# Performance work log

Measured on AMD Instinct MI355X. Metric: run time of the kernel, lower is better.

The kernel has to match this reference:

```python
"""Two-layer interleaved hybrid trunk for a diffusion / flow-matching generator over latent tokens.

A context sequence is an un-noised prefix that shares every layer weight with the latent tokens.
Layer i uses token mixer (i mod 2): 0 -> bidirectional RG-LRU (Griffin/Hawk recurrent block),
1 -> bidirectional gated DeltaNet (Qwen3-Next style, chunked). The gated DeltaNet layer scans the latent
grid in column-major order. Every layer is a macaron sandwich: half-step SwiGLU FFN, token mixer,
half-step SwiGLU FFN. Each sub-layer is pre-RMSNorm with adaLN shift/scale/gate taken from SiLU(c)
(latent) or SiLU(c_ctx) (context). Context tokens read only context tokens; latent recurrent scans
start from the final context state of the same direction.

Inputs:  x (BATCH, SEQ, D_MODEL), c (BATCH, D_MODEL), ctx (BATCH, CTX_LEN, D_MODEL), c_ctx (D_MODEL,)
         plus per-layer weights (see setup_inputs).
Output:  latent stream (BATCH, SEQ, D_MODEL) after the final RMSNorm.
"""
import jax, jax.numpy as jnp
from jax import lax
import numpy as np

D_MODEL = 1024
BATCH = 4
SEQ = 4096
DEPTH = 2

GRID_W = 64
CTX_LEN = 256
N_MIXERS = 2
D_FF = 2816
NORM_EPS = 1e-6
CONV_W = 4
CONV_LEFT = CONV_W // 2
D_RNN = 1024
LRU_HEADS = 4
LRU_BW = D_RNN // LRU_HEADS
LRU_C = 8.0
DN_HEADS = 8
DN_DK = 128
DN_DV = 128
DN_CHUNK = 64
DN_QK = DN_HEADS * DN_DK
DN_VW = DN_HEADS * DN_DV
DN_QKV = 2 * DN_QK + DN_VW
DN_PROJ = DN_QKV + DN_VW + 4 * DN_HEADS


F32 = jnp.float32


def rms_norm(x, g):
    xf = x.astype(F32)
    y = xf * lax.rsqrt(jnp.mean(xf * xf, axis=-1, keepdims=True) + NORM_EPS)
    return (y * g.astype(F32)).astype(x.dtype)


def l2norm(x):
    xf = x.astype(F32)
    return xf * lax.rsqrt(jnp.sum(xf * xf, axis=-1, keepdims=True) + NORM_EPS)


def adaln(x, g, m):
    return rms_norm(x, g) * (1.0 + m[:, 1]) + m[:, 0]


def swiglu(h, w_in, w_out):
    gu = h @ w_in
    return (jax.nn.silu(gu[..., :D_FF]) * gu[..., D_FF:]) @ w_out


def centred_conv(u, w, b=None):
    t = u.shape[1]
    up = jnp.pad(u, ((0, 0), (CONV_LEFT, CONV_W - 1 - CONV_LEFT), (0, 0)))
    out = up[:, 0:t] * w[0]
    for j in range(1, CONV_W):
        out = out + up[:, j:j + t] * w[j]
    if b is not None:
        out = out + b
    return out


def to_col_major(h, rows):
    b, s, d = h.shape
    return h.reshape(b, rows, GRID_W, d).transpose(0, 2, 1, 3).reshape(b, s, d)


def from_col_major(h, rows):
    b, s, d = h.shape
    return h.reshape(b, GRID_W, rows, d).transpose(0, 2, 1, 3).reshape(b, s, d)


def linear_scan(a, b, h0):
    b = b.at[:, 0].add(a[:, 0] * h0)

    def combine(l, r):
        return (l[0] * r[0], r[0] * l[1] + r[1])

    _, h = lax.associative_scan(combine, (a, b), axis=1)
    return h


def lru_dir_gates(u, w_gate, b_gate, lam):
    bsz, t, _ = u.shape
    gates = jnp.einsum('bthi,ghij->gbthj', u.reshape(bsz, t, LRU_HEADS, LRU_BW), w_gate)
    gates = jax.nn.sigmoid((gates.reshape(2, bsz, t, D_RNN) + b_gate[:, None, None, :]).astype(F32))
    log_a = -LRU_C * gates[0] * jax.nn.softplus(-lam.astype(F32))
    a = jnp.exp(log_a)
    bterm = jnp.sqrt(-jnp.expm1(2.0 * log_a)) * gates[1] * u.astype(F32)
    return a, bterm


def lru_bidir(u, w_gate, b_gate, lam, h0_f, h0_b):
    a_f, b_f = lru_dir_gates(u, w_gate[0], b_gate[0], lam[0])
    h_f = linear_scan(a_f, b_f, h0_f)
    a_b, b_b = lru_dir_gates(jnp.flip(u, 1), w_gate[1], b_gate[1], lam[1])
    h_b_rev = linear_scan(a_b, b_b, h0_b)
    return h_f + jnp.flip(h_b_rev, 1), h_f[:, -1], h_b_rev[:, -1]


def rglru_mixer(h_lat, h_ctx, w_in, conv_w, conv_b, w_gate, b_gate, lam, w_out, ctx_out):
    def branch_in(h):
        p = h @ w_in
        return p[..., :D_RNN], centred_conv(p[..., D_RNN:], conv_w, conv_b)

    def readout(y, r):
        return (jax.nn.gelu(y.astype(F32)) * r) @ w_out

    y_c, u_c = branch_in(h_ctx)
    h0 = jnp.zeros((h_ctx.shape[0], D_RNN), F32)
    r_c, s_f, s_b = lru_bidir(u_c, w_gate, b_gate, lam, h0, h0)
    y_l, u_l = branch_in(h_lat)
    r_l, _, _ = lru_bidir(u_l, w_gate, b_gate, lam, s_f, s_b)
    out = readout(y_l, r_l).astype(h_lat.dtype)
    out_c = readout(y_c, r_c).astype(h_ctx.dtype) if ctx_out else None
    return out, out_c


def chunk_gated_delta(q, k, v, g, beta, s0):
    bsz, t, h, _ = q.shape
    dv = v.shape[-1]
    c = DN_CHUNK
    n = t // c

    def chunks(a):
        a = a.reshape((bsz, n, c, h) + a.shape[3:])
        return jnp.moveaxis(jnp.moveaxis(a, 1, 0), 3, 2)

    q, k, v = (chunks(a.astype(F32)) for a in (q, k, v))
    g = chunks(g.astype(F32))
    beta = chunks(beta.astype(F32))
    g_cum = jnp.cumsum(g, axis=-1)
    idx = jnp.arange(c)
    incl = idx[:, None] >= idx[None, :]
    strict = idx[:, None] > idx[None, :]
    decay = jnp.exp(jnp.where(incl, g_cum[..., :, None] - g_cum[..., None, :], -jnp.inf))
    kb = k * beta[..., None]
    a_mat = jnp.where(strict, jnp.einsum('nbhcd,nbhed->nbhce', kb, k) * decay, 0.0) + jnp.eye(c, dtype=F32)
    rhs = jnp.concatenate([v * beta[..., None], kb * jnp.exp(g_cum)[..., None]], axis=-1)
    sol = lax.linalg.triangular_solve(a_mat, rhs, left_side=True, lower=True, unit_diagonal=True)
    u, w = sol[..., :dv], sol[..., dv:]
    qk = jnp.einsum('nbhcd,nbhed->nbhce', q, k) * decay
    q_dec = q * jnp.exp(g_cum)[..., None]
    k_dec = k * jnp.exp(g_cum[..., -1:] - g_cum)[..., None]
    g_tot = jnp.exp(g_cum[..., -1])

    def step(s, inp):
        qk_c, qd_c, kd_c, u_c, w_c, gt_c = inp
        v_new = u_c - jnp.einsum('bhcd,bhde->bhce', w_c, s)
        o = jnp.einsum('bhcd,bhde->bhce', qd_c, s) + jnp.einsum('bhce,bhef->bhcf', qk_c, v_new)
        s = s * gt_c[..., None, None] + jnp.einsum('bhcd,bhce->bhde', kd_c, v_new)
        return s, o

    s_fin, o = lax.scan(step, s0, (qk, q_dec, k_dec, u, w, g_tot))
    o = o.transpose(1, 0, 3, 2, 4).reshape(bsz, t, h, dv)
    return o, s_fin


def dn_inputs(h, w_in, conv_w, a_log, dt_bias):
    bsz, t, _ = h.shape
    proj = h @ w_in
    qkv = jax.nn.silu(centred_conv(proj[..., :DN_QKV], conv_w))
    q = l2norm(qkv[..., :DN_QK].reshape(bsz, t, DN_HEADS, DN_DK)) * (DN_DK ** -0.5)
    k = l2norm(qkv[..., DN_QK:2 * DN_QK].reshape(bsz, t, DN_HEADS, DN_DK))
    v = qkv[..., 2 * DN_QK:].reshape(bsz, t, DN_HEADS, DN_DV).astype(F32)
    z = proj[..., DN_QKV:DN_QKV + DN_VW].reshape(bsz, t, DN_HEADS, DN_DV)
    ab = proj[..., DN_QKV + DN_VW:].astype(F32).reshape(bsz, t, 2, 2, DN_HEADS)
    g = -jnp.exp(a_log.astype(F32)) * jax.nn.softplus(ab[:, :, 0] + dt_bias.astype(F32))
    beta = jax.nn.sigmoid(ab[:, :, 1])
    return q, k, v, z, g, beta


def dn_bidir(q, k, v, g, beta, s0_f, s0_b):
    o_f, s_f = chunk_gated_delta(q, k, v, g[:, :, 0], beta[:, :, 0], s0_f)
    fl = lambda a: jnp.flip(a, 1)
    o_b, s_b = chunk_gated_delta(fl(q), fl(k), fl(v), fl(g[:, :, 1]), fl(beta[:, :, 1]), s0_b)
    return o_f + fl(o_b), s_f, s_b


def deltanet_mixer(h_lat, h_ctx, w_in, conv_w, a_log, dt_bias, g_norm, w_out, ctx_out):
    def readout(o, z):
        y = rms_norm(o, g_norm) * jax.nn.silu(z.astype(F32))
        return y.reshape(o.shape[0], o.shape[1], DN_VW) @ w_out

    qc, kc, vc, zc, gc, bc = dn_inputs(h_ctx, w_in, conv_w, a_log, dt_bias)
    s0 = jnp.zeros((h_ctx.shape[0], DN_HEADS, DN_DK, DN_DV), F32)
    oc, s_f, s_b = dn_bidir(qc, kc, vc, gc, bc, s0, s0)
    q, k, v, z, g, beta = dn_inputs(h_lat, w_in, conv_w, a_log, dt_bias)
    o, _, _ = dn_bidir(q, k, v, g, beta, s_f, s_b)
    out = readout(o, z).astype(h_lat.dtype)
    out_c = readout(oc, zc).astype(h_ctx.dtype) if ctx_out else None
    return out, out_c


def setup_inputs(seed: int = 0) -> dict:
    key = jax.random.key(seed)
    ks = jax.random.split(key, 24)
    n_a = (DEPTH + 1) // 2
    n_b = DEPTH // 2
    nrm = lambda k, shape, fan_in, gain=1.0: gain * jax.random.normal(k, shape, F32) * (fan_in ** -0.5)
    a_base = jax.random.uniform(ks[13], (n_a, 2, D_RNN), F32, 0.9, 0.999) ** (1.0 / LRU_C)
    dt = jnp.exp(jax.random.uniform(ks[17], (n_b, 2, DN_HEADS), F32, np.log(1e-3), np.log(1e-1)))
    return {
        "x": jax.random.normal(ks[0], (BATCH, SEQ, D_MODEL), F32),
        "c": jax.random.normal(ks[1], (BATCH, D_MODEL), F32),
        "ctx": jax.random.normal(ks[2], (BATCH, CTX_LEN, D_MODEL), F32),
        "c_ctx": jax.random.normal(ks[3], (D_MODEL,), F32),
        "w_ada": nrm(ks[4], (DEPTH, D_MODEL, 9 * D_MODEL), D_MODEL, 0.5),
        "b_ada": 0.02 * jax.random.normal(ks[5], (DEPTH, 9 * D_MODEL), F32),
        "g_sub": 1.0 + 0.05 * jax.random.normal(ks[6], (DEPTH, 3, D_MODEL), F32),
        "ffn_w_in": nrm(ks[7], (DEPTH, 2, D_MODEL, 2 * D_FF), D_MODEL),
        "ffn_w_out": nrm(ks[8], (DEPTH, 2, D_FF, D_MODEL), D_FF),
        "lru_w_in": nrm(ks[9], (n_a, D_MODEL, 2 * D_RNN), D_MODEL),
        "lru_conv_w": nrm(ks[10], (n_a, CONV_W, D_RNN), CONV_W),
        "lru_conv_b": 0.02 * jax.random.normal(ks[11], (n_a, D_RNN), F32),
        "lru_w_gate": nrm(ks[12], (n_a, 2, 2, LRU_HEADS, LRU_BW, LRU_BW), LRU_BW),
        "lru_b_gate": 0.02 * jax.random.normal(ks[14], (n_a, 2, 2, D_RNN), F32),
        "lru_lambda": jnp.log(a_base) - jnp.log1p(-a_base),
        "lru_w_out": nrm(ks[15], (n_a, D_RNN, D_MODEL), D_RNN),
        "dn_w_in": nrm(ks[16], (n_b, D_MODEL, DN_PROJ), D_MODEL),
        "dn_conv_w": nrm(ks[18], (n_b, CONV_W, DN_QKV), CONV_W),
        "dn_a_log": jnp.log(jax.random.uniform(ks[19], (n_b, 2, DN_HEADS), F32, 1.0, 16.0)),
        "dn_dt_bias": dt + jnp.log(-jnp.expm1(-dt)),
        "dn_g_norm": 1.0 + 0.05 * jax.random.normal(ks[20], (n_b, DN_DV), F32),
        "dn_w_out": nrm(ks[21], (n_b, DN_VW, D_MODEL), DN_VW),
        "g_final": 1.0 + 0.05 * jax.random.normal(ks[22], (D_MODEL,), F32),
    }


def reference(x, c, ctx, c_ctx, w_ada, b_ada, g_sub, ffn_w_in, ffn_w_out,
              lru_w_in, lru_conv_w, lru_conv_b, lru_w_gate, lru_b_gate, lru_lambda, lru_w_out,
              dn_w_in, dn_conv_w, dn_a_log, dn_dt_bias, dn_g_norm, dn_w_out, g_final):
    bsz, seq, d = x.shape
    rows = seq // GRID_W
    c_silu = jax.nn.silu(c)
    cc_silu = jax.nn.silu(c_ctx)[None]
    xc = ctx
    for i in range(DEPTH):
        last = i == DEPTH - 1
        j = i // N_MIXERS
        m = (c_silu @ w_ada[i] + b_ada[i]).reshape(bsz, 3, 3, 1, d)
        mc = (cc_silu @ w_ada[i] + b_ada[i]).reshape(1, 3, 3, 1, d)
        x = x + 0.5 * m[:, 0, 2] * swiglu(adaln(x, g_sub[i, 0], m[:, 0]), ffn_w_in[i, 0], ffn_w_out[i, 0])
        xc = xc + 0.5 * mc[:, 0, 2] * swiglu(adaln(xc, g_sub[i, 0], mc[:, 0]), ffn_w_in[i, 0], ffn_w_out[i, 0])
        h = adaln(x, g_sub[i, 1], m[:, 1])
        hc = adaln(xc, g_sub[i, 1], mc[:, 1])
        if i % N_MIXERS == 0:
            o, oc = rglru_mixer(h, hc, lru_w_in[j], lru_conv_w[j], lru_conv_b[j], lru_w_gate[j],
                                lru_b_gate[j], lru_lambda[j], lru_w_out[j], not last)
        else:
            o, oc = deltanet_mixer(to_col_major(h, rows), hc, dn_w_in[j], dn_conv_w[j], dn_a_log[j],
                                   dn_dt_bias[j], dn_g_norm[j], dn_w_out[j], not last)
            o = from_col_major(o, rows)
        x = x + m[:, 1, 2] * o
        x = x + 0.5 * m[:, 2, 2] * swiglu(adaln(x, g_sub[i, 2], m[:, 2]), ffn_w_in[i, 1], ffn_w_out[i, 1])
        if not last:
            xc = xc + mc[:, 1, 2] * oc
            xc = xc + 0.5 * mc[:, 2, 2] * swiglu(adaln(xc, g_sub[i, 2], mc[:, 2]), ffn_w_in[i, 1], ffn_w_out[i, 1])
    return rms_norm(x, g_final)
```

## Files before the change

### kernel.hip

```cpp
#include <hip/hip_runtime.h>
#include <cstdio>
#include <cstdint>

#ifndef MK_PER_PHASE
#define MK_PER_PHASE 0
#endif

#define LAS __attribute__((address_space(3)))
typedef unsigned short bf16_t;
typedef short bf16x8 __attribute__((ext_vector_type(8)));
typedef float f32x4 __attribute__((ext_vector_type(4)));
typedef float f32x2 __attribute__((ext_vector_type(2)));
typedef unsigned u32x4 __attribute__((ext_vector_type(4)));
typedef unsigned u32x2 __attribute__((ext_vector_type(2)));

constexpr int D = 1024, NB = 4, SEQ = 4096, CTXL = 256, DFF = 2816;
constexpr int ML = NB * SEQ, MC = NB * CTXL, MT = ML + MC;
constexpr int NQ = MT / 64;
constexpr int MODL = 5 * 9 * D;
constexpr int DNP = 4128, DNPP = 4352;
constexpr float EPS = 1e-6f;

constexpr size_t MiB = 1u << 20;
constexpr size_t WS_CTL = 0, CTL_ZERO_BYTES = 2 * MiB;
constexpr size_t WS_MOD = 1 * MiB;
constexpr size_t WS_W1 = 2 * MiB, W1_SZ = (size_t)2 * DFF * D * 2;
constexpr size_t WS_W2 = 46 * MiB, W2_SZ = (size_t)D * DFF * 2;
constexpr size_t WS_WLIN = 68 * MiB, WS_WLG = 72 * MiB, WS_WLO = 74 * MiB, WS_WDIN = 76 * MiB, WS_WDO = 85 * MiB;
constexpr size_t WS_SP8 = 84 * MiB + 768 * 1024;
constexpr size_t WS_XC = 87 * MiB;
constexpr size_t WS_XN = 91 * MiB;
constexpr size_t WS_H = 125 * MiB;
constexpr size_t WS_Y = 125 * MiB, WS_UP = 159 * MiB, WS_U = 193 * MiB, WS_AGGA = 227 * MiB, WS_AGGB = 230 * MiB, WS_CARRY = 233 * MiB;
constexpr size_t WS_Z = 13 * MiB;
constexpr size_t WS_GC = 48 * MiB;
constexpr size_t WS_HALO = 53 * MiB;
constexpr size_t WS_O = 91 * MiB;
constexpr size_t WS_QKV = 155 * MiB;
constexpr size_t WS_VC = 257 * MiB;
constexpr size_t WS_T = 291 * MiB, WS_P = 317 * MiB;
constexpr size_t WS_AB = 343 * MiB, WS_END = 346 * MiB;
constexpr size_t WS_RO2 = WS_QKV;
static_assert(WS_W1 + 4 * W1_SZ <= WS_W2 && WS_W2 + 4 * W2_SZ <= WS_WLIN && WS_WDIN + (size_t)DNPP * D * 2 <= WS_WDO, "weights map");
static_assert(WS_XN + (size_t)MT * D * 2 <= WS_H && WS_H + (size_t)MT * DFF * 2 <= WS_AGGA, "activation map");
static_assert(WS_Z >= WS_W1 + W1_SZ && WS_Z + (size_t)MT * D * 2 <= WS_GC && WS_GC + (size_t)4352 * 1024 <= WS_HALO && WS_HALO + (size_t)NQ * 3 * 3072 * 2 <= WS_W2 + 3 * W2_SZ, "DeltaNet records over dead weights");
static_assert(WS_O + (size_t)ML * D * 4 <= WS_QKV && WS_QKV + (size_t)MT * 3072 * 2 <= WS_VC && WS_VC + (size_t)2176 * 16384 <= WS_T && WS_T + (size_t)4352 * 6144 <= WS_P && WS_P + (size_t)4352 * 6144 <= WS_AB && WS_AB + (size_t)MT * 32 * 4 <= WS_END, "DeltaNet map");
constexpr int CW_BAR = 4096;

constexpr int RING_BYTES = 131072, LDSCTL_OFF = RING_BYTES, MISC_OFF = LDSCTL_OFF + 320, LDS_BYTES = 147456;
constexpr int NWAVES = 8;

#define RLX_AGENT __ATOMIC_RELAXED, __HIP_MEMORY_SCOPE_AGENT
#define LDS_WAIT() asm volatile("s_waitcnt lgkmcnt(0)" ::: "memory")
__device__ __forceinline__ unsigned f2bf(float f) { unsigned u = __builtin_bit_cast(unsigned, f); return (u + 0x7fffu + ((u >> 16) & 1u)) >> 16; }
__device__ __forceinline__ unsigned pk2(float lo, float hi) { return f2bf(lo) | (f2bf(hi) << 16); }
__device__ __forceinline__ float bflo(unsigned w) { return __builtin_bit_cast(float, w << 16); }
__device__ __forceinline__ float bfhi(unsigned w) { return __builtin_bit_cast(float, w & 0xffff0000u); }
__device__ __forceinline__ float sigmoidf_(float x) { return 1.0f / (1.0f + expf(-x)); }
__device__ __forceinline__ float siluf_(float x) { return x / (1.0f + expf(-x)); }
__device__ __forceinline__ float softplusf_(float x) { return fmaxf(x, 0.f) + log1pf(expf(-fabsf(x))); }
__device__ __forceinline__ float fexp_(float x) { return __builtin_amdgcn_exp2f(x * 1.4426950408889634f); }
__device__ __forceinline__ float fsigmoid_(float x) { return __builtin_amdgcn_rcpf(1.0f + fexp_(-x)); }
__device__ __forceinline__ float fgelu_tanh(float x) { const float z = 0.7978845608028654f * (x + 0.044715f * x * x * x); const float t = 1.0f - 2.0f * __builtin_amdgcn_rcpf(1.0f + fexp_(2.0f * z)); return 0.5f * x * (1.0f + t); }
__device__ __forceinline__ float gelu_tanh(float x) { const float t = tanhf(0.7978845608028654f * (x + 0.044715f * x * x * x)); return 0.5f * x * (1.0f + t); }
__device__ __forceinline__ float wave_sum(float v) {
#pragma unroll
    for (int o = 1; o < 64; o <<= 1) v += __shfl_xor(v, o);
    return v;
}

namespace pg8 {
constexpr int BM = 256, BK = 64, HALF = 128, HTB = HALF * BK * 2, STAGE_BYTES = 8 * HTB, NXCD = 8, WGM = 8;
__host__ __device__ __forceinline__ int lds_byte(int r, int c) { const int st = (r >> 4) * 2 + (c >> 5), rr = r & 15, cc = c & 31, ob = rr * 64 + cc * 2; return st * 1024 + (ob ^ (((ob >> 9) & 1) << 5)); }
__host__ __device__ __forceinline__ void stage_rc(int b, int& R, int& C) { const int st = b / 1024, sb = b % 1024, swz = sb ^ (((sb >> 9) & 1) << 5); R = (st >> 1) * 16 + swz / 64; C = (st & 1) * 32 + (swz % 64) / 2; }
__host__ __device__ __forceinline__ int perm32(int rho) { const int n = rho >> 4, i = rho & 15; return 8 * (i >> 2) + 4 * n + (i & 3); }

struct Unit { int pm, pn, r; };
struct Gemm { const bf16_t* A; const bf16_t* Bt; int M, N, K, lda, hdiv; };

struct StaticOrder {
    int nM, nN, nwg, G, c, rep;
    __host__ __device__ void init(int M, int N, int G_, int c_, int rep_ = 1) { nM = M / BM; nN = N / BM; nwg = nM * nN; G = G_; c = c_; rep = rep_; }
    __host__ __device__ bool next(int i, Unit& u) const {
        const int nc = c < nwg ? (nwg - c + G - 1) / G : 0;
        if (i >= nc * rep) return false;
        u.r = i / nc; const long L = (long)(i % nc) * G + c;
        int wgid = (int)L; { const int q = nwg / NXCD, r = nwg % NXCD, xcd = wgid % NXCD, off = wgid / NXCD; wgid = (xcd < r ? xcd * (q + 1) : r * (q + 1) + (xcd - r) * q) + off; }
        const int nig = WGM * nN, gid = wgid / nig, fm = gid * WGM, gsz = (nM - fm) < WGM ? (nM - fm) : WGM;
        u.pm = fm + ((wgid % nig) % gsz); u.pn = (wgid % nig) / gsz; return true;
    }
    __device__ __forceinline__ void a_ready(const Unit&) const {}
    __device__ __forceinline__ void done(const Unit&) const {}
};

__device__ __forceinline__ unsigned cvt_pk_bf16(float lo, float hi) { unsigned r; asm volatile("v_cvt_pk_bf16_f32 %0, %1, %2" : "=v"(r) : "v"(lo), "v"(hi)); return r; }

template <class Epi, class Sched, bool ALIGN_EPI = true, bool SP2 = true>
__device__ __forceinline__ void gemm_phase(LAS unsigned char* lds, const Gemm g, const Sched& S, const Epi& E) {
    const int tid = threadIdx.x, wid = __builtin_amdgcn_readfirstlane(tid >> 6), lane = tid & 63, wr = wid >> 2, wc = wid & 3, fr = lane & 15, fq = lane >> 4;
    const int K = g.K, nt = K / BK, lda = g.lda;
    unsigned voffA[2], voffB[2];
#pragma unroll
    for (int i = 0; i < 2; ++i) { int R, C; stage_rc(tid * 16 + i * 8192, R, C); const int Rb = Epi::PERM ? ((R & ~31) + perm32(R & 31)) : R;
        voffA[i] = (unsigned)(R * lda + C) * 2u; voffB[i] = (unsigned)(Rb * K + C) * 2u; }
    const size_t kstep = (size_t)(BK * 2);
    const size_t hstepA = (size_t)HALF * lda * 2, hstepB = (size_t)HALF * K * 2;
    const size_t tstepA = 2 * hstepA, tstepB = 2 * hstepB;
    const unsigned ldsw = (unsigned)wid * 1024u;
    const int aoff = lds_byte(wr * 64 + fr, fq * 8), boff = lds_byte(wc * 32 + fr, fq * 8);
#define PG8_SA(b, h) (((b) * 2 + (h)) * HTB)
#define PG8_SB(b, h) ((4 + (b) * 2 + (h)) * HTB)
#define PG8_STAGE(bufoff, gbase, voff) do { _Pragma("unroll") for (int _i = 0; _i < 2; ++_i) \
        __builtin_amdgcn_global_load_lds((const unsigned*)((const char*)(gbase) + (voff)[_i]), (LAS unsigned*)(lds + (bufoff) + ldsw + _i * 8192), 16, 0, 0); } while (0)
#define PG8_LDA(dst, b, h) do { _Pragma("unroll") for (int m = 0; m < 4; ++m) _Pragma("unroll") for (int k = 0; k < 2; ++k) dst[m][k] = *(const LAS bf16x8*)(lds + PG8_SA(b, h) + aoff + m * 2048 + k * 1024); } while (0)
#define PG8_LDB(dst, b, h) do { _Pragma("unroll") for (int n = 0; n < 2; ++n) _Pragma("unroll") for (int k = 0; k < 2; ++k) dst[n][k] = *(const LAS bf16x8*)(lds + PG8_SB(b, h) + boff + n * 2048 + k * 1024); } while (0)
#define PG8_MMA(ai, bj, At, Bt) do { __builtin_amdgcn_s_setprio(1); _Pragma("unroll") for (int m = 0; m < 4; ++m) _Pragma("unroll") for (int n = 0; n < 2; ++n) _Pragma("unroll") for (int k = 0; k < 2; ++k) \
        acc[ai][bj][m][n] = __builtin_amdgcn_mfma_f32_16x16x32_bf16(Bt[n][k], At[m][k], acc[ai][bj][m][n], 0, 0, 0); __builtin_amdgcn_s_setprio(0); } while (0)
#define PG8_WAIT_V(n) asm volatile("s_waitcnt vmcnt(" #n ")" ::: "memory")
#define PG8_WAIT_L(n) asm volatile("s_waitcnt lgkmcnt(" #n ")" ::: "memory")
#define PG8_BAR __builtin_amdgcn_s_barrier()
#define PG8_SCHED __builtin_amdgcn_sched_barrier(0)
#define PG8_ABASE(u) ((const char*)g.A + (size_t)(u).pm * tstepA + (g.hdiv ? (size_t)((u).pn / g.hdiv) * (size_t)K * 2 : (size_t)0))
    Unit cur, nxt; int ui = 0;
    if (!S.next(0, cur)) return;
    f32x4 acc[2][2][4][2];
#pragma unroll
    for (int a = 0; a < 2; ++a)
#pragma unroll
        for (int b = 0; b < 2; ++b)
#pragma unroll
            for (int m = 0; m < 4; ++m)
#pragma unroll
                for (int n = 0; n < 2; ++n) acc[a][b][m][n] = (f32x4){0.f, 0.f, 0.f, 0.f};
    bf16x8 At[4][2], B0[2][2], B1[2][2];
    const char* cA = PG8_ABASE(cur); const char* cB = (const char*)g.Bt + (size_t)cur.pn * tstepB;
    S.a_ready(cur);
    if constexpr (SP2) {
        PG8_STAGE(PG8_SB(0, 0), cB, voffB); PG8_STAGE(PG8_SB(0, 1), cB + hstepB, voffB); PG8_STAGE(PG8_SA(0, 0), cA, voffA); PG8_STAGE(PG8_SA(0, 1), cA + hstepA, voffA);
        if (wr == 1) PG8_BAR;
        PG8_WAIT_V(2); PG8_BAR;
        PG8_STAGE(PG8_SB(1, 0), cB + kstep, voffB); PG8_STAGE(PG8_SA(1, 0), cA + kstep, voffA); PG8_STAGE(PG8_SB(1, 1), cB + hstepB + kstep, voffB);
        PG8_WAIT_V(6); PG8_BAR;
    } else {
        PG8_STAGE(PG8_SB(0, 0), cB, voffB); PG8_STAGE(PG8_SA(0, 0), cA, voffA); PG8_STAGE(PG8_SB(0, 1), cB + hstepB, voffB); PG8_STAGE(PG8_SA(0, 1), cA + hstepA, voffA);
        if (wr == 1) PG8_BAR;
        PG8_WAIT_V(4); PG8_BAR;
        PG8_STAGE(PG8_SB(1, 0), cB + kstep, voffB); PG8_STAGE(PG8_SA(1, 0), cA + kstep, voffA); PG8_STAGE(PG8_SB(1, 1), cB + hstepB + kstep, voffB);
        PG8_WAIT_V(6); PG8_BAR;
    }
    for (;;) {
        const bool has_next = S.next(ui + 1, nxt);
        const char* nA = has_next ? PG8_ABASE(nxt) : cA; const char* nB = has_next ? (const char*)g.Bt + (size_t)nxt.pn * tstepB : cB;
        for (int t = 0; t < nt; t += 2) {
            const bool last = (t == nt - 2);
            const char* a1 = cA + (size_t)(t + 1) * kstep;
            const char* a2 = last ? nA : cA + (size_t)(t + 2) * kstep; const char* b2 = last ? nB : cB + (size_t)(t + 2) * kstep;
            const char* a3 = a2 + kstep; const char* b3 = b2 + kstep;
            if (last && has_next) S.a_ready(nxt);
            if constexpr (SP2) {
            PG8_LDB(B0, 0, 0); PG8_LDB(B1, 0, 1); PG8_SCHED; PG8_LDA(At, 0, 0); PG8_STAGE(PG8_SA(1, 1), a1 + hstepA, voffA);
            PG8_WAIT_V(8); PG8_WAIT_L(0); PG8_BAR; PG8_MMA(0, 0, At, B0); PG8_MMA(0, 1, At, B1); PG8_BAR; PG8_SCHED;
            PG8_LDA(At, 0, 1); PG8_STAGE(PG8_SB(0, 0), b2, voffB); PG8_STAGE(PG8_SB(0, 1), b2 + hstepB, voffB); PG8_STAGE(PG8_SA(0, 0), a2, voffA);
            PG8_WAIT_V(8); PG8_WAIT_L(0); PG8_BAR; PG8_MMA(1, 0, At, B0); PG8_MMA(1, 1, At, B1); PG8_BAR; PG8_SCHED;
            PG8_LDB(B0, 1, 0); PG8_LDB(B1, 1, 1); PG8_SCHED; PG8_LDA(At, 1, 0); PG8_STAGE(PG8_SA(0, 1), a2 + hstepA, voffA);
            PG8_WAIT_V(8); PG8_WAIT_L(0); PG8_BAR; PG8_MMA(0, 0, At, B0); PG8_MMA(0, 1, At, B1); PG8_BAR; PG8_SCHED;
            PG8_LDA(At, 1, 1); PG8_STAGE(PG8_SB(1, 0), b3, voffB); PG8_STAGE(PG8_SB(1, 1), b3 + hstepB, voffB); PG8_STAGE(PG8_SA(1, 0), a3, voffA);
            PG8_WAIT_V(8); PG8_WAIT_L(0); PG8_BAR; PG8_MMA(1, 0, At, B0); PG8_MMA(1, 1, At, B1); PG8_BAR; PG8_SCHED;
            } else {
            PG8_LDB(B0, 0, 0); PG8_SCHED; PG8_LDA(At, 0, 0); PG8_STAGE(PG8_SA(1, 1), a1 + hstepA, voffA);
            PG8_WAIT_L(8); PG8_BAR; PG8_WAIT_L(0); PG8_MMA(0, 0, At, B0); PG8_BAR; PG8_SCHED;
            PG8_LDB(B1, 0, 1); PG8_STAGE(PG8_SB(0, 0), b2, voffB);
            PG8_BAR; PG8_WAIT_L(0); PG8_MMA(0, 1, At, B1); PG8_BAR;
            PG8_LDA(At, 0, 1); PG8_STAGE(PG8_SA(0, 0), a2, voffA);
            PG8_BAR; PG8_WAIT_L(0); PG8_MMA(1, 0, At, B0); PG8_BAR; PG8_SCHED;
            PG8_STAGE(PG8_SB(0, 1), b2 + hstepB, voffB);
            PG8_WAIT_V(6); PG8_BAR; PG8_MMA(1, 1, At, B1); PG8_BAR;
            PG8_LDB(B0, 1, 0); PG8_SCHED; PG8_LDA(At, 1, 0); PG8_STAGE(PG8_SA(0, 1), a2 + hstepA, voffA);
            PG8_WAIT_L(8); PG8_BAR; PG8_WAIT_L(0); PG8_MMA(0, 0, At, B0); PG8_BAR; PG8_SCHED;
            PG8_LDB(B1, 1, 1); PG8_STAGE(PG8_SB(1, 0), b3, voffB);
            PG8_BAR; PG8_WAIT_L(0); PG8_MMA(0, 1, At, B1); PG8_BAR;
            PG8_LDA(At, 1, 1); PG8_STAGE(PG8_SA(1, 0), a3, voffA);
            PG8_BAR; PG8_WAIT_L(0); PG8_MMA(1, 0, At, B0); PG8_BAR; PG8_SCHED;
            PG8_STAGE(PG8_SB(1, 1), b3 + hstepB, voffB);
            PG8_WAIT_V(6); PG8_BAR; PG8_MMA(1, 1, At, B1); PG8_BAR;
            }
        }
        if constexpr (ALIGN_EPI) { if (wr == 0) PG8_BAR; }
        E(acc, cur, wr, wc, fr, fq); S.done(cur);
        if (!has_next) break;
#pragma unroll
        for (int a = 0; a < 2; ++a)
#pragma unroll
            for (int b = 0; b < 2; ++b)
#pragma unroll
                for (int m = 0; m < 4; ++m)
#pragma unroll
                    for (int n = 0; n < 2; ++n) acc[a][b][m][n] = (f32x4){0.f, 0.f, 0.f, 0.f};
        cur = nxt; cA = nA; cB = nB; ++ui;
        if constexpr (ALIGN_EPI) { if (wr == 1) PG8_BAR; }
    }
    PG8_WAIT_V(0);
    if constexpr (!ALIGN_EPI) { if (wr == 0) PG8_BAR; }
    PG8_BAR;
#undef PG8_SA
#undef PG8_SB
#undef PG8_STAGE
#undef PG8_LDA
#undef PG8_LDB
#undef PG8_MMA
#undef PG8_WAIT_V
#undef PG8_WAIT_L
#undef PG8_BAR
#undef PG8_SCHED
#undef PG8_ABASE
}

struct EpiBf16 {
    static constexpr bool PERM = true;
    bf16_t* O; int ldc; int split_cols; size_t split_stride;
    __device__ __forceinline__ void operator()(const f32x4 (&acc)[2][2][4][2], const Unit& u, int wr, int wc, int fr, int fq) const {
        const int row0 = u.pm * BM + wr * 64 + fr; int colt = u.pn * BM; bf16_t* base = O;
        if (split_cols) { const int t = colt / split_cols; base += (size_t)t * split_stride; colt -= t * split_cols; }
        const int col0 = colt + wc * 32 + 8 * fq;
#pragma unroll
        for (int ai = 0; ai < 2; ++ai)
#pragma unroll
            for (int m = 0; m < 4; ++m) { bf16_t* rowp = base + (size_t)(row0 + ai * HALF + m * 16) * ldc + col0;
#pragma unroll
                for (int bj = 0; bj < 2; ++bj) { const f32x4 v0 = acc[ai][bj][m][0], v1 = acc[ai][bj][m][1];
                    u32x4 w; w.x = cvt_pk_bf16(v0[0], v0[1]); w.y = cvt_pk_bf16(v0[2], v0[3]); w.z = cvt_pk_bf16(v1[0], v1[1]); w.w = cvt_pk_bf16(v1[2], v1[3]);
                    *(u32x4*)(rowp + bj * HALF) = w; } }
    }
};
struct EpiSwiglu {
    static constexpr bool PERM = false;
    bf16_t* Hout;
    __device__ __forceinline__ void operator()(const f32x4 (&acc)[2][2][4][2], const Unit& u, int wr, int wc, int fr, int fq) const {
        const int row0 = u.pm * BM + wr * 64 + fr, col0 = u.pn * 128 + wc * 16 + 4 * fq;
#pragma unroll
        for (int ai = 0; ai < 2; ++ai)
#pragma unroll
            for (int m = 0; m < 4; ++m) { bf16_t* rowp = Hout + (size_t)(row0 + ai * HALF + m * 16) * DFF + col0;
#pragma unroll
                for (int bj = 0; bj < 2; ++bj) { const f32x4 gt = acc[ai][bj][m][0], up = acc[ai][bj][m][1]; float h[4];
#pragma unroll
                    for (int i = 0; i < 4; ++i) h[i] = gt[i] / (1.0f + __expf(-gt[i])) * up[i];
                    u32x2 w; w.x = cvt_pk_bf16(h[0], h[1]); w.y = cvt_pk_bf16(h[2], h[3]);
                    *(u32x2*)(rowp + bj * 64) = w; } }
    }
};
struct EpiResid {
    static constexpr bool PERM = false;
    const float* base_lat; const float* base_ctx; float* out_lat; float* out_ctx; const float* gate; float gs;
    __device__ __forceinline__ void operator()(const f32x4 (&acc)[2][2][4][2], const Unit& u, int wr, int wc, int fr, int fq) const {
        const bool lat = u.pm < ML / BM; const int set = lat ? (u.pm >> 4) : 4;
        const float* bp = lat ? base_lat + (size_t)u.pm * BM * D : base_ctx + (size_t)(u.pm - ML / BM) * BM * D;
        float* op = lat ? out_lat + (size_t)u.pm * BM * D : out_ctx + (size_t)(u.pm - ML / BM) * BM * D;
        const int col0 = u.pn * BM + wc * 32 + 4 * fq;
        f32x4 gv[2][2];
#pragma unroll
        for (int bj = 0; bj < 2; ++bj)
#pragma unroll
            for (int n = 0; n < 2; ++n) gv[bj][n] = *(const f32x4*)(gate + (size_t)set * 9 * D + col0 + bj * HALF + n * 16) * (u.r ? 0.f : gs);
#pragma unroll
        for (int ai = 0; ai < 2; ++ai)
#pragma unroll
            for (int m = 0; m < 4; ++m) { const size_t off = (size_t)(wr * 64 + fr + ai * HALF + m * 16) * D + col0;
#pragma unroll
                for (int bj = 0; bj < 2; ++bj)
#pragma unroll
                    for (int n = 0; n < 2; ++n) { const f32x4 bs = *(const f32x4*)(bp + off + bj * HALF + n * 16); *(f32x4*)(op + off + bj * HALF + n * 16) = bs + gv[bj][n] * acc[ai][bj][m][n]; }
                if (m & 1) asm volatile("" ::: "memory"); }
    }
};
struct EpiDnIn {
    static constexpr bool PERM = true;
    bf16_t* QKVP; bf16_t* Z; float* AB; bf16_t* HALO;
    __device__ __forceinline__ void operator()(const f32x4 (&acc)[2][2][4][2], const Unit& u, int wr, int wc, int fr, int fq) const {
#pragma unroll
        for (int ai = 0; ai < 2; ++ai)
#pragma unroll
            for (int m = 0; m < 4; ++m) {
                const int r = u.pm * BM + ai * HALF + wr * 64 + m * 16 + fr; int sr = r;
                if (r < ML) { const int s = r & (SEQ - 1); sr = (r & ~(SEQ - 1)) + ((s & 63) << 6) + (s >> 6); }
                if (u.pn < 16) {
                    bf16_t* rowp = (u.pn < 12) ? QKVP + (size_t)sr * 3072 + u.pn * BM : Z + (size_t)sr * D + (u.pn - 12) * BM;
                    rowp += wc * 32 + 8 * fq;
#pragma unroll
                    for (int bj = 0; bj < 2; ++bj) { const f32x4 v0 = acc[ai][bj][m][0], v1 = acc[ai][bj][m][1];
                        u32x4 w; w.x = cvt_pk_bf16(v0[0], v0[1]); w.y = cvt_pk_bf16(v0[2], v0[3]); w.z = cvt_pk_bf16(v1[0], v1[1]); w.w = cvt_pk_bf16(v1[2], v1[3]);
                        *(u32x4*)(rowp + bj * HALF) = w;
                        if (u.pn < 12) { const int p63 = sr & 63; if (p63 == 0 || p63 >= 62) *(u32x4*)(HALO + ((size_t)(sr >> 6) * 3 + (p63 == 0 ? 0 : p63 - 61)) * 3072 + u.pn * BM + wc * 32 + 8 * fq + bj * HALF) = w; } }
                } else if (wc == 0) {
                    float* rowp = AB + (size_t)sr * 32 + 8 * fq;
                    *(f32x4*)(rowp) = acc[ai][0][m][0]; *(f32x4*)(rowp + 4) = acc[ai][0][m][1];
                }
            }
    }
};
template <int PASS> struct EpiGates {
    static constexpr bool PERM = false;
    const bf16_t* U; const bf16_t* Y; bf16_t* RO; const float* bgate; const float* lam; float* agga; float* aggb; const float* carry;
    __device__ __forceinline__ void operator()(const f32x4 (&acc)[2][2][4][2], const Unit& u, int wr, int wc, int fr, int fq) const {
        const int ch0 = (u.pn >> 2) * 256 + (u.pn & 3) * 64 + wc * 16 + fq * 4;
#pragma unroll
        for (int ai = 0; ai < 2; ++ai) {
            const int q = u.pm * 4 + ai * 2 + wr;
            f32x4 hsum[4];
#pragma unroll
            for (int dir = 0; dir < 2; ++dir) {
                const f32x4 br = *(const f32x4*)(bgate + (dir * 2 + 0) * D + ch0), bi = *(const f32x4*)(bgate + (dir * 2 + 1) * D + ch0);
                const f32x4 sp8 = *(const f32x4*)(lam + dir * D + ch0);
                const size_t qo = ((size_t)dir * NQ + q) * D + ch0;
                f32x4 hin, Ac = {1.f, 1.f, 1.f, 1.f};
                if (PASS == 0) hin = (f32x4){0.f, 0.f, 0.f, 0.f}; else hin = *(const f32x4*)(carry + qo);
#pragma unroll
                for (int mm = 0; mm < 4; ++mm) {
                    const int m = dir == 0 ? mm : 3 - mm;
                    const u32x2 w = *(const u32x2*)(U + (size_t)(q * 64 + m * 16 + fr) * D + ch0);
                    const f32x4 uv = {bflo(w.x), bfhi(w.x), bflo(w.y), bfhi(w.y)};
                    const f32x4 pr = acc[ai][dir][m][0] + br, pi = acc[ai][dir][m][1] + bi;
                    f32x4 a, b;
#pragma unroll
                    for (int i = 0; i < 4; ++i) { const float rg = fsigmoid_(pr[i]), ig = fsigmoid_(pi[i]); const float la = -sp8[i] * rg;
                        a[i] = fexp_(la); b[i] = __builtin_amdgcn_sqrtf(fmaxf(1.0f - a[i] * a[i], 0.f)) * ig * uv[i]; }
#pragma unroll
                    for (int d = 1; d < 16; d <<= 1) {
                        f32x4 ap, bp; bool ok;
                        if (dir == 0) { ok = fr >= d;
#pragma unroll
                            for (int i = 0; i < 4; ++i) { ap[i] = __shfl_up(a[i], d, 16); bp[i] = __shfl_up(b[i], d, 16); } }
                        else { ok = fr + d < 16;
#pragma unroll
                            for (int i = 0; i < 4; ++i) { ap[i] = __shfl_down(a[i], d, 16); bp[i] = __shfl_down(b[i], d, 16); } }
                        if (ok) { b = a * bp + b; a = a * ap; }
                    }
                    f32x4 at, bt;
#pragma unroll
                    for (int i = 0; i < 4; ++i) { at[i] = __shfl(a[i], dir == 0 ? 15 : 0, 16); bt[i] = __shfl(b[i], dir == 0 ? 15 : 0, 16); }
                    if (PASS == 1) { const f32x4 h = a * hin + b; if (dir == 0) hsum[m] = h; else hsum[m] = hsum[m] + h; }
                    hin = at * hin + bt; Ac = Ac * at;
                    asm volatile("" ::: "memory");
                }
                if (PASS == 0) { if (fr == 0) { *(f32x4*)(agga + qo) = Ac; *(f32x4*)(aggb + qo) = hin; } }
            }
            if (PASS == 1) {
#pragma unroll
                for (int m = 0; m < 4; ++m) { const size_t off = (size_t)(q * 64 + m * 16 + fr) * D + ch0; const u32x2 w = *(const u32x2*)(Y + off);
                    const float y0 = bflo(w.x), y1 = bfhi(w.x), y2 = bflo(w.y), y3 = bfhi(w.y);
                    u32x2 o; o.x = cvt_pk_bf16(fgelu_tanh(y0) * hsum[m][0], fgelu_tanh(y1) * hsum[m][1]); o.y = cvt_pk_bf16(fgelu_tanh(y2) * hsum[m][2], fgelu_tanh(y3) * hsum[m][3]);
                    *(u32x2*)(RO + off) = o; }
            }
        }
    }
};
}

#define XB_TMO      128
#define XB_XCNT(j)  (256  + 64 * (j))
#define XB_XSUB(j)  (1280 + 64 * (j))
#define XB_XGEN(j)  (2304 + 64 * (j))
#define XB_TOP      3328
#define XB_TOPGEN   3392
#define XCD_BAR_WORDS 3456
#define XB_SPIN_CAP (1u << 18)
__device__ __forceinline__ unsigned xb_ld(unsigned* p)              { return __hip_atomic_load(p, __ATOMIC_RELAXED, __HIP_MEMORY_SCOPE_AGENT); }
__device__ __forceinline__ unsigned xb_add(unsigned* p, unsigned v) { return __hip_atomic_fetch_add(p, v, __ATOMIC_RELAXED, __HIP_MEMORY_SCOPE_AGENT); }
__device__ __forceinline__ unsigned xb_xcc_id() { return (unsigned)__builtin_amdgcn_s_getreg((3 << 11) | 20) & 0xFu; }
#define XB_SPIN(cond, bar) do { unsigned _sp = 0; while (cond) { __builtin_amdgcn_s_sleep(1); \
    if ((++_sp & 255u) == 0u) { if (xb_ld(&(bar)[XB_TMO])) break; if (_sp > XB_SPIN_CAP) { atomicAdd(&(bar)[XB_TMO], 1u); break; } } } } while (0)
struct XcdBarrier { unsigned* bar; unsigned x; volatile LAS unsigned* st; };
__device__ __forceinline__ XcdBarrier xcd_barrier_post(unsigned* bar, volatile LAS unsigned* st) {
    XcdBarrier b; b.bar = bar; b.x = xb_xcc_id(); b.st = st;
    if (threadIdx.x == 0) (void)xb_add(&bar[XB_XCNT(b.x)], 1u);
    return b;
}
__device__ __forceinline__ void xcd_barrier_complete(unsigned* bar, unsigned x, unsigned& nloc, unsigned& nx) {
    const unsigned G = gridDim.x * gridDim.y * gridDim.z;
    unsigned sum, cnt, mine, sp = 0u;
    for (;;) {
        sum = 0u; cnt = 0u; mine = 0u;
#pragma unroll
        for (unsigned j = 0; j < 16; ++j) { const unsigned c = xb_ld(&bar[XB_XCNT(j)]); sum += c; cnt += (c > 0u) ? 1u : 0u; mine = (j == x) ? c : mine; }
        if (sum == G) break;
        __builtin_amdgcn_s_sleep(1);
        if ((++sp & 255u) == 0u) { if (xb_ld(&bar[XB_TMO])) break; if (sp > XB_SPIN_CAP) { atomicAdd(&bar[XB_TMO], 1u); break; } }
    }
    nloc = mine > 0u ? mine : 1u; nx = cnt > 0u ? cnt : 1u;
}
__device__ __forceinline__ void xcd_barrier(const XcdBarrier& b) {
    asm volatile("s_waitcnt vmcnt(0)" ::: "memory");
    __syncthreads();
    if (threadIdx.x == 0) {
        unsigned* bar = b.bar;
        __builtin_amdgcn_s_waitcnt(0);
        unsigned nloc = b.st[0], nx = b.st[1];
        if (nloc == 0u) { xcd_barrier_complete(bar, b.x, nloc, nx); b.st[0] = nloc; b.st[1] = nx; }
        const unsigned old = xb_add(&bar[XB_XSUB(b.x)], 1u);
        const unsigned gen = old / nloc;
        if (old + 1u == (gen + 1u) * nloc) {
            __builtin_amdgcn_fence(__ATOMIC_RELEASE, "agent");
            asm volatile("s_waitcnt vmcnt(0)" ::: "memory");
            const unsigned og = xb_add(&bar[XB_TOP], 1u);
            const unsigned tg = og / nx;
            if (og + 1u == (tg + 1u) * nx) xb_add(&bar[XB_TOPGEN], 1u);
            else XB_SPIN(xb_ld(&bar[XB_TOPGEN]) == tg, bar);
            __builtin_amdgcn_fence(__ATOMIC_ACQUIRE, "agent");
            xb_add(&bar[XB_XGEN(b.x)], 1u);
            asm volatile("s_waitcnt vmcnt(0)" ::: "memory");
        } else {
            XB_SPIN(xb_ld(&bar[XB_XGEN(b.x)]) == gen, bar);
            __builtin_amdgcn_fence(__ATOMIC_ACQUIRE, "agent");
            asm volatile("s_waitcnt vmcnt(0)" ::: "memory");
        }
    }
    __syncthreads();
}

struct Args { const float* in[23]; float* out; unsigned char* ws; int ph_lo, ph_hi; };
struct Frame { LAS unsigned char* lds; int tid, lane, wave, vcu, G; };

struct MapId { __device__ __forceinline__ int operator()(int s) const { return s; } };
struct MapW1 { __device__ __forceinline__ int operator()(int s) const { const int n = s >= DFF ? 1 : 0, hid = s - n * DFF, rem = hid & 127; return (hid >> 7) * 256 + (rem >> 6) * 128 + ((rem >> 4) & 3) * 32 + n * 16 + (rem & 15); } };
struct MapWG { int dir, gate; __device__ __forceinline__ int operator()(int ch) const { return (ch >> 6) * 256 + dir * 128 + ((ch >> 4) & 3) * 32 + gate * 16 + (ch & 15); } };
template <class RowMap>
__device__ __forceinline__ void transpose_item(const float* src, int ld, int item, int nblk, bf16_t* dst, int Kd, LAS float* scr, int lane, const RowMap rm) {
    const int kb = item / nblk, nb = item % nblk, k0 = 64 * kb, n0 = 32 * nb;
#pragma unroll 8
    for (int i = 0; i < 32; ++i) { const int kk = 2 * i + (lane >> 5); scr[kk * 33 + (lane & 31)] = src[(size_t)(k0 + kk) * ld + n0 + (lane & 31)]; }
    LDS_WAIT(); asm volatile("" ::: "memory");
    const int c = lane & 7;
#pragma unroll
    for (int j = 0; j < 4; ++j) { const int n = (lane >> 3) + 8 * j; const LAS float* s = scr + (8 * c) * 33 + n;
        u32x4 o; o.x = pk2(s[0 * 33], s[1 * 33]); o.y = pk2(s[2 * 33], s[3 * 33]); o.z = pk2(s[4 * 33], s[5 * 33]); o.w = pk2(s[6 * 33], s[7 * 33]);
        *(u32x4*)(dst + (size_t)rm(n0 + n) * Kd + k0 + 8 * c) = o; }
    LDS_WAIT(); asm volatile("" ::: "memory");
}

__device__ __forceinline__ void p_prologue(const Frame& F, const Args& a) {
    unsigned char* ws = a.ws;
    LAS float* scr = (LAS float*)(F.lds + F.wave * 16384);
    const int gw = F.vcu * NWAVES + F.wave, NGW = F.G * NWAVES;
    constexpr int I_W1 = (D / 64) * (2 * DFF / 32), I_W2 = (DFF / 64) * (D / 32), I_LIN = (D / 64) * (2048 / 32), I_LG = (256 / 64) * (256 / 32), I_SQ = (D / 64) * (D / 32), I_DIN = (D / 64) * (DNP / 32);
    constexpr int NITEMS = 4 * I_W1 + 4 * I_W2 + I_LIN + 16 * I_LG + I_SQ + I_DIN + I_SQ;
    for (int it = gw; it < NITEMS; it += NGW) {
        int r = it;
        if (r < 4 * I_W1) { const int w = r / I_W1; transpose_item(a.in[7] + (size_t)w * D * 2 * DFF, 2 * DFF, r % I_W1, 2 * DFF / 32, (bf16_t*)(ws + WS_W1 + ((w + 1) & 3) * W1_SZ), D, scr, F.lane, MapW1()); continue; } r -= 4 * I_W1;
        if (r < 4 * I_W2) { const int w = r / I_W2; transpose_item(a.in[8] + (size_t)w * DFF * D, D, r % I_W2, D / 32, (bf16_t*)(ws + WS_W2 + w * W2_SZ), DFF, scr, F.lane, MapId()); continue; } r -= 4 * I_W2;
        if (r < I_LIN) { transpose_item(a.in[9], 2048, r, 2048 / 32, (bf16_t*)(ws + WS_WLIN), D, scr, F.lane, MapId()); continue; } r -= I_LIN;
        if (r < 16 * I_LG) { const int j = r / I_LG, dir = j >> 3, gate = (j >> 2) & 1, head = j & 3;
            transpose_item(a.in[12] + (size_t)j * 256 * 256, 256, r % I_LG, 256 / 32, (bf16_t*)(ws + WS_WLG) + (size_t)head * 1024 * 256, 256, scr, F.lane, MapWG{dir, gate}); continue; } r -= 16 * I_LG;
        if (r < I_SQ) { transpose_item(a.in[15], D, r, D / 32, (bf16_t*)(ws + WS_WLO), D, scr, F.lane, MapId()); continue; } r -= I_SQ;
        if (r < I_DIN) { transpose_item(a.in[16], DNP, r, DNP / 32, (bf16_t*)(ws + WS_WDIN), D, scr, F.lane, MapId()); continue; } r -= I_DIN;
        transpose_item(a.in[21], D, r, D / 32, (bf16_t*)(ws + WS_WDO), D, scr, F.lane, MapId());
    }
    const size_t gt = (size_t)F.vcu * (NWAVES * 64) + F.tid, GT = (size_t)F.G * NWAVES * 64;
    { u32x4* p = (u32x4*)(ws + WS_WDIN + (size_t)DNP * D * 2); const size_t n = (size_t)(DNPP - DNP) * D * 2 / 16; for (size_t i = gt; i < n; i += GT) p[i] = (u32x4){0u, 0u, 0u, 0u}; }
    if (gt < 2 * D) ((float*)(ws + WS_SP8))[gt] = 8.0f * softplusf_(-a.in[14][gt]);
    float* MOD = (float*)(ws + WS_MOD);
    for (int it = F.vcu; it < 2 * 18 * 32; it += F.G) {
        const int l = it / (18 * 32), rem = it % (18 * 32), cb = rem >> 5, kc = rem & 31, col = cb * 512 + F.tid;
        const float* w = a.in[4] + (size_t)l * D * 9 * D + (size_t)(kc * 32) * 9 * D + col;
        float s[5] = {0.f, 0.f, 0.f, 0.f, 0.f};
#pragma unroll 4
        for (int k = 0; k < 32; ++k) { const float wv = w[(size_t)k * 9 * D]; const int kk = kc * 32 + k;
#pragma unroll
            for (int st = 0; st < 5; ++st) { const float cv = st < 4 ? a.in[1][st * D + kk] : a.in[3][kk]; s[st] += siluf_(cv) * wv; } }
        const float bias = kc == 0 ? a.in[5][l * 9 * D + col] : 0.f;
#pragma unroll
        for (int st = 0; st < 5; ++st) atomicAdd(MOD + (size_t)l * MODL + st * 9 * D + col, s[st] + bias);
    }
}

__device__ __forceinline__ void p_norm(const Frame& F, const float* xl, const float* xc, int nrows, const float* g, const float* mod, bf16_t* XN) {
    const int gw = F.vcu * NWAVES + F.wave, NGW = F.G * NWAVES;
    for (int r = gw; r < nrows; r += NGW) {
        const float* src = r < ML ? xl + (size_t)r * D : xc + (size_t)(r - ML) * D; const int set = r < ML ? (r >> 12) : 4;
        const f32x4* x4 = (const f32x4*)src + F.lane; const f32x4* g4 = (const f32x4*)g + F.lane;
        const f32x4* sh4 = (const f32x4*)(mod + (size_t)set * 9 * D) + F.lane; const f32x4* sc4 = (const f32x4*)(mod + (size_t)set * 9 * D + D) + F.lane;
        f32x4 v[4]; float ss = 0.f;
#pragma unroll
        for (int j = 0; j < 4; ++j) { v[j] = x4[64 * j]; ss += (v[j].x * v[j].x + v[j].y * v[j].y) + (v[j].z * v[j].z + v[j].w * v[j].w); }
        const float rstd = 1.0f / sqrtf(wave_sum(ss) * (1.0f / D) + EPS);
        u32x2* o8 = (u32x2*)(XN + (size_t)r * D) + F.lane;
#pragma unroll
        for (int j = 0; j < 4; ++j) { const f32x4 y = v[j] * rstd * g4[64 * j] * (sc4[64 * j] + 1.0f) + sh4[64 * j]; u32x2 w; w.x = pk2(y.x, y.y); w.y = pk2(y.z, y.w); o8[64 * j] = w; }
    }
}
__device__ __forceinline__ void p_final(const Frame& F, float* x, const float* g) {
    const int gw = F.vcu * NWAVES + F.wave, NGW = F.G * NWAVES;
    for (int r = gw; r < ML; r += NGW) {
        f32x4* x4 = (f32x4*)(x + (size_t)r * D) + F.lane; const f32x4* g4 = (const f32x4*)g + F.lane;
        f32x4 v[4]; float ss = 0.f;
#pragma unroll
        for (int j = 0; j < 4; ++j) { v[j] = x4[64 * j]; ss += (v[j].x * v[j].x + v[j].y * v[j].y) + (v[j].z * v[j].z + v[j].w * v[j].w); }
        const float rstd = 1.0f / sqrtf(wave_sum(ss) * (1.0f / D) + EPS);
#pragma unroll
        for (int j = 0; j < 4; ++j) x4[64 * j] = v[j] * rstd * g4[64 * j];
    }
}
__device__ __forceinline__ void p_lru_conv(const Frame& F, const bf16_t* UP, const float* cw, const float* cb, bf16_t* U) {
    const size_t gt = (size_t)F.vcu * (NWAVES * 64) + F.tid, GT = (size_t)F.G * NWAVES * 64;
    for (size_t idx = gt; idx < (size_t)MT * 128; idx += GT) {
        const int r = (int)(idx >> 7), c8 = (int)(idx & 127) * 8;
        int pos, len; if (r < ML) { pos = r & (SEQ - 1); len = SEQ; } else { pos = (r - ML) & (CTXL - 1); len = CTXL; }
        float o[8];
#pragma unroll
        for (int i = 0; i < 8; ++i) o[i] = cb[c8 + i];
#pragma unroll
        for (int j = 0; j < 4; ++j) { const int p = pos + j - 2; if (p < 0 || p >= len) continue;
            const u32x4 w = *(const u32x4*)(UP + (size_t)(r + j - 2) * D + c8); const float* cwj = cw + j * D + c8;
            o[0] += bflo(w.x) * cwj[0]; o[1] += bfhi(w.x) * cwj[1]; o[2] += bflo(w.y) * cwj[2]; o[3] += bfhi(w.y) * cwj[3];
            o[4] += bflo(w.z) * cwj[4]; o[5] += bfhi(w.z) * cwj[5]; o[6] += bflo(w.w) * cwj[6]; o[7] += bfhi(w.w) * cwj[7]; }
        u32x4 ov; ov.x = pk2(o[0], o[1]); ov.y = pk2(o[2], o[3]); ov.z = pk2(o[4], o[5]); ov.w = pk2(o[6], o[7]);
        *(u32x4*)(U + (size_t)r * D + c8) = ov;
    }
}
__device__ __forceinline__ void p_lru_carry(const Frame& F, const float* agga, const float* aggb, float* carry) {
    const int idx = F.vcu * (NWAVES * 64) + F.tid;
    if (idx >= NB * 2 * D) return;
    const int ch = idx & (D - 1), dir = (idx >> 10) & 1, b = idx >> 11;
    float st = 0.f;
    for (int n = 0; n < 68; ++n) {
        int q; if (n < 4) q = 256 + 4 * b + (dir == 0 ? n : 3 - n); else q = 64 * b + (dir == 0 ? n - 4 : 63 - (n - 4));
        const size_t o = ((size_t)dir * NQ + q) * D + ch;
        carry[o] = st; st = agga[o] * st + aggb[o];
    }
}
typedef float f32x16 __attribute__((ext_vector_type(16)));
__device__ __forceinline__ int kperm(int s, int hh, int j) { return 16 * s + 8 * (j >> 2) + 4 * hh + (j & 3); }
__device__ __forceinline__ int crow(int reg, int hh) { return (reg & 3) + 8 * (reg >> 2) + 4 * hh; }
__device__ __forceinline__ size_t dn_frag_off(int q, int h, int seg, int f, int l) {
    return ((size_t)(64 * q + 4 * f + (l >> 4)) * 3072 + seg * 1024 + h * 128) * 2 + (size_t)(l & 15) * 16;
}
__device__ __forceinline__ bf16x8 pack8(const f32x16& v, int s) {
    u32x4 w; w.x = pg8::cvt_pk_bf16(v[8 * s + 0], v[8 * s + 1]); w.y = pg8::cvt_pk_bf16(v[8 * s + 2], v[8 * s + 3]); w.z = pg8::cvt_pk_bf16(v[8 * s + 4], v[8 * s + 5]); w.w = pg8::cvt_pk_bf16(v[8 * s + 6], v[8 * s + 7]);
    return __builtin_bit_cast(bf16x8, w);
}
#define MFMA32(a, b, c) __builtin_amdgcn_mfma_f32_32x32x16_bf16((a), (b), (c), 0, 0, 0)

constexpr int PL_KS = 0, PL_QS = 17408, PL_VS = 34816, PL_AP = 0, PL_KK = 52224, PL_QK = 68864, PL_TS = 85504, PL_GC = 103936, PL_BETA = 104448, PL_G = 104960;
__device__ __forceinline__ void p_dn_prep(const Frame& F, unsigned char* ws, const float* cw, const float* a_log, const float* dt_bias) {
    bf16_t* QKV = (bf16_t*)(ws + WS_QKV); const bf16_t* HALO = (const bf16_t*)(ws + WS_HALO); const float* AB = (const float*)(ws + WS_AB);
    const int tid = F.tid, lane = F.lane, wave = F.wave;
    { const size_t gt = (size_t)F.vcu * (NWAVES * 64) + tid, GT = (size_t)F.G * NWAVES * 64; u32x4* p = (u32x4*)(ws + WS_O); const size_t n = (size_t)ML * D * 4 / 16; for (size_t i = gt; i < n; i += GT) p[i] = (u32x4){0u, 0u, 0u, 0u}; }
    LAS bf16_t* Ks = (LAS bf16_t*)(F.lds + PL_KS); LAS bf16_t* Qs = (LAS bf16_t*)(F.lds + PL_QS); LAS bf16_t* Vs = (LAS bf16_t*)(F.lds + PL_VS);
    LAS float* Ap = (LAS float*)(F.lds + PL_AP); LAS float* KKs = (LAS float*)(F.lds + PL_KK); LAS float* QKs = (LAS float*)(F.lds + PL_QK);
    LAS bf16_t* Ts = (LAS bf16_t*)(F.lds + PL_TS); LAS float* gcb = (LAS float*)(F.lds + PL_GC); LAS float* betab = (LAS float*)(F.lds + PL_BETA); LAS float* Gs = (LAS float*)(F.lds + PL_G);
    for (int it = F.vcu; it < NQ * 8; it += F.G) {
        const int q = it >> 3, h = it & 7;
        int cpos, nch; if (q < 256) { cpos = q & 63; nch = 64; } else { cpos = (q - 256) & 3; nch = 4; }
#ifndef PREP_SKIP
#define PREP_SKIP 0
#endif
        if (!(PREP_SKIP & 1)) {
            const int tok = tid >> 3, c0 = (tid & 7) * 16;
#pragma unroll
            for (int seg = 0; seg < 3; ++seg) {
                float x[16];
#pragma unroll
                for (int i = 0; i < 16; ++i) x[i] = 0.f;
#pragma unroll
                for (int j = 0; j < 4; ++j) {
                    const int tt = tok + j - 2; const bf16_t* rp = nullptr;
                    if (tt >= 0 && tt < 64) rp = QKV + (size_t)(64 * q + tt) * 3072;
                    else if (tt < 0) { if (cpos > 0) rp = HALO + ((size_t)(q - 1) * 3 + (tt + 3)) * 3072; }
                    else { if (cpos + 1 < nch) rp = HALO + ((size_t)(q + 1) * 3 + 0) * 3072; }
                    if (rp) { const u32x4 w0 = *(const u32x4*)(rp + seg * 1024 + h * 128 + c0), w1 = *(const u32x4*)(rp + seg * 1024 + h * 128 + c0 + 8);
                        const float* cwj = cw + j * 3072 + seg * 1024 + h * 128 + c0;
                        x[0] += bflo(w0.x) * cwj[0]; x[1] += bfhi(w0.x) * cwj[1]; x[2] += bflo(w0.y) * cwj[2]; x[3] += bfhi(w0.y) * cwj[3];
                        x[4] += bflo(w0.z) * cwj[4]; x[5] += bfhi(w0.z) * cwj[5]; x[6] += bflo(w0.w) * cwj[6]; x[7] += bfhi(w0.w) * cwj[7];
                        x[8] += bflo(w1.x) * cwj[8]; x[9] += bfhi(w1.x) * cwj[9]; x[10] += bflo(w1.y) * cwj[10]; x[11] += bfhi(w1.y) * cwj[11];
                        x[12] += bflo(w1.z) * cwj[12]; x[13] += bfhi(w1.z) * cwj[13]; x[14] += bflo(w1.w) * cwj[14]; x[15] += bfhi(w1.w) * cwj[15]; }
                }
                float ss = 0.f;
#pragma unroll
                for (int i = 0; i < 16; ++i) { x[i] = siluf_(x[i]); ss += x[i] * x[i]; }
                float sc = 1.0f;
                if (seg < 2) { ss += __shfl_xor(ss, 1); ss += __shfl_xor(ss, 2); ss += __shfl_xor(ss, 4); sc = (seg == 0 ? 0.08838834764831845f : 1.0f) / sqrtf(ss + EPS); }
                u32x4 o0, o1;
                o0.x = pk2(x[0] * sc, x[1] * sc); o0.y = pk2(x[2] * sc, x[3] * sc); o0.z = pk2(x[4] * sc, x[5] * sc); o0.w = pk2(x[6] * sc, x[7] * sc);
                o1.x = pk2(x[8] * sc, x[9] * sc); o1.y = pk2(x[10] * sc, x[11] * sc); o1.z = pk2(x[12] * sc, x[13] * sc); o1.w = pk2(x[14] * sc, x[15] * sc);
                LAS bf16_t* dst = (seg == 0 ? Qs : (seg == 1 ? Ks : Vs)) + tok * 136 + c0;
                *(LAS u32x4*)dst = o0; *(LAS u32x4*)(dst + 8) = o1;
            }
            if (tid < 128) {
                const int dir = tid >> 6, n = tid & 63; const float* abr = AB + (size_t)(64 * q + n) * 32;
                const float g = -expf(a_log[dir * 8 + h]) * softplusf_(abr[dir * 8 + h] + dt_bias[dir * 8 + h]);
                const float bet = sigmoidf_(abr[16 + dir * 8 + h]);
                float c = g;
#pragma unroll
                for (int d = 1; d < 64; d <<= 1) { const float o = dir == 0 ? __shfl_up(c, d, 64) : __shfl_down(c, d, 64); if (dir == 0 ? (n >= d) : (n + d < 64)) c += o; }
                gcb[dir * 64 + n] = c; betab[dir * 64 + n] = bet;
                if (n == (dir == 0 ? 63 : 0)) Gs[dir] = c;
            }
        }
        __syncthreads();
        if (!(PREP_SKIP & 2)) {
            const int r = lane & 31, hh = lane >> 5, mi = (wave >> 1) & 1, mj = wave & 1;
            const LAS bf16_t* Xa = (wave < 4 ? Ks : Qs) + (32 * mi + r) * 136 + 8 * hh; const LAS bf16_t* Xb = Ks + (32 * mj + r) * 136 + 8 * hh;
            f32x16 acc;
#pragma unroll
            for (int i = 0; i < 16; ++i) acc[i] = 0.f;
#pragma unroll
            for (int ks = 0; ks < 8; ++ks) { const bf16x8 a = *(const LAS bf16x8*)(Xa + 16 * ks), b = *(const LAS bf16x8*)(Xb + 16 * ks); acc = MFMA32(a, b, acc); }
            LAS float* dst = (wave < 4 ? KKs : QKs) + 32 * mj + r;
#pragma unroll
            for (int reg = 0; reg < 16; ++reg) dst[(32 * mi + crow(reg, hh)) * 65] = acc[reg];
#pragma unroll 1
            for (int e = 0; e < 6; ++e) {
                const int idx = tid + 512 * e, f = idx >> 6, l = idx & 63, fr_ = l & 31, fh = l >> 5; u32x4 w; int seg, ff;
                if (f < 32) { ff = f & 15; seg = f < 16 ? 1 : 0; const int mt = ff >> 3, t = (ff >> 1) & 3, s2 = ff & 1;
                    const LAS bf16_t* src = (f < 16 ? Ks : Qs) + (32 * mt + fr_) * 136 + 32 * t + 16 * s2 + 4 * fh;
                    const u32x2 lo = *(const LAS u32x2*)src, hi = *(const LAS u32x2*)(src + 8); w.x = lo.x; w.y = lo.y; w.z = hi.x; w.w = hi.y; }
                else { ff = f - 32; seg = 2; const int t = ff >> 2, mt = (ff >> 1) & 1, s2 = ff & 1; unsigned short v8[8];
#pragma unroll
                    for (int j = 0; j < 8; ++j) v8[j] = Ks[(32 * mt + kperm(s2, fh, j)) * 136 + 32 * t + fr_];
                    w.x = v8[0] | ((unsigned)v8[1] << 16); w.y = v8[2] | ((unsigned)v8[3] << 16); w.z = v8[4] | ((unsigned)v8[5] << 16); w.w = v8[6] | ((unsigned)v8[7] << 16); }
                *(u32x4*)((unsigned char*)QKV + dn_frag_off(q, h, seg, ff, l)) = w;
            }
            { const int blk = wave, dvq = blk >> 1, mt = blk & 1, c = lane & 31; unsigned short v16[16];
#pragma unroll
                for (int reg = 0; reg < 16; ++reg) v16[reg] = Vs[(32 * mt + crow(reg, hh)) * 136 + 32 * dvq + c];
                u32x4 w0, w1; w0.x = v16[0] | ((unsigned)v16[1] << 16); w0.y = v16[2] | ((unsigned)v16[3] << 16); w0.z = v16[4] | ((unsigned)v16[5] << 16); w0.w = v16[6] | ((unsigned)v16[7] << 16);
                w1.x = v16[8] | ((unsigned)v16[9] << 16); w1.y = v16[10] | ((unsigned)v16[11] << 16); w1.z = v16[12] | ((unsigned)v16[13] << 16); w1.w = v16[14] | ((unsigned)v16[15] << 16);
                u32x4* vp = (u32x4*)(ws + WS_VC + ((size_t)(it * 4 + dvq) * 2 + mt) * 2048 + lane * 32); vp[0] = w0; vp[1] = w1; }
        }
        __syncthreads();
        if (!(PREP_SKIP & 4)) {
#pragma unroll 2
            for (int e = 0; e < 16; ++e) { const int idx = tid + 512 * e, dir = idx >> 12, ip = (idx >> 6) & 63, jp = idx & 63, n = dir ? 63 - ip : ip, m = dir ? 63 - jp : jp;
                Ap[idx] = jp < ip ? betab[dir * 64 + n] * KKs[n * 65 + m] * fexp_(gcb[dir * 64 + n] - gcb[dir * 64 + m]) : 0.f; }
#pragma unroll 1
            for (int e = 0; e < 2; ++e) { const int idx = tid + 512 * e; if (idx < 768) { const int dir = idx / 384, rem = idx % 384, fb = rem >> 6, l = rem & 63, blk = fb >> 1, s2 = fb & 1, fr_ = l & 31, fh = l >> 5;
                const int mi = blk == 0 ? 0 : (blk == 1 ? 1 : (dir == 0 ? 1 : 0)), mj = blk == 0 ? 0 : (blk == 1 ? 1 : (dir == 0 ? 0 : 1));
                const int n = 32 * mi + fr_; float pv[8];
#pragma unroll
                for (int j = 0; j < 8; ++j) { const int m = 32 * mj + kperm(s2, fh, j); const bool ok = dir == 0 ? (m <= n) : (m >= n);
                    pv[j] = ok ? QKs[n * 65 + m] * fexp_(gcb[dir * 64 + n] - gcb[dir * 64 + m]) : 0.f; }
                u32x4 w; w.x = pk2(pv[0], pv[1]); w.y = pk2(pv[2], pv[3]); w.z = pk2(pv[4], pv[5]); w.w = pk2(pv[6], pv[7]);
                *(u32x4*)(ws + WS_P + ((size_t)(it * 2 + dir) * 6 + fb) * 1024 + l * 16) = w; } }
            if (tid < 128) { const int dir = tid >> 6, n = tid & 63; float* rec = (float*)(ws + WS_GC + (size_t)(it * 2 + dir) * 1024);
                rec[n] = gcb[dir * 64 + n]; rec[64 + n] = betab[dir * 64 + n]; if (n == 0) rec[128] = Gs[dir]; }
        }
        __syncthreads();
        if (!(PREP_SKIP & 8) && wave < 2) {
            const LAS float* Arow = Ap + wave * 4096; float Tc[64];
#pragma unroll
            for (int i = 0; i < 64; ++i) {
                float acc = (i == lane) ? 1.f : 0.f;
#pragma unroll
                for (int j4 = 0; j4 < (i + 3) / 4; ++j4) { const f32x4 a = *(const LAS f32x4*)(Arow + i * 64 + 4 * j4);
#pragma unroll
                    for (int jj = 0; jj < 4; ++jj) if (4 * j4 + jj < i) acc -= a[jj] * Tc[4 * j4 + jj]; }
                Tc[i] = acc;
            }
            const int m = wave ? 63 - lane : lane;
#pragma unroll
            for (int i = 0; i < 64; ++i) { const int n = wave ? 63 - i : i; Ts[(wave * 64 + n) * 72 + m] = (bf16_t)f2bf(Tc[i]); }
        }
        __syncthreads();
        {
#pragma unroll 1
            for (int e = 0; e < 2; ++e) { const int idx = tid + 512 * e; if (idx < 768) { const int dir = idx / 384, rem = idx % 384, fb = rem >> 6, l = rem & 63, blk = fb >> 1, s2 = fb & 1, fr_ = l & 31, fh = l >> 5;
                const int mi = blk == 0 ? 0 : (blk == 1 ? 1 : (dir == 0 ? 1 : 0)), mj = blk == 0 ? 0 : (blk == 1 ? 1 : (dir == 0 ? 0 : 1));
                const LAS bf16_t* src = Ts + (dir * 64 + 32 * mi + fr_) * 72 + 32 * mj + 16 * s2 + 4 * fh;
                const u32x2 lo = *(const LAS u32x2*)src, hi = *(const LAS u32x2*)(src + 8); u32x4 w; w.x = lo.x; w.y = lo.y; w.z = hi.x; w.w = hi.y;
                *(u32x4*)(ws + WS_T + ((size_t)(it * 2 + dir) * 6 + fb) * 1024 + l * 16) = w; } }
        }
        __syncthreads();
    }
}

constexpr int CH_BUF = 62464;
__device__ __forceinline__ void p_dn_chain(const Frame& F, const unsigned char* ws, float* O) {
    const int lane = F.lane, wave = F.wave, hh = lane >> 5;
    for (int item = blockIdx.x; item < 64; item += F.G) {
        const int b = item >> 4, h = (item >> 1) & 7, dir = item & 1, dvq = wave & 3;
        f32x16 S[4];
#pragma unroll
        for (int t = 0; t < 4; ++t)
#pragma unroll
            for (int i = 0; i < 16; ++i) S[t][i] = 0.f;
        u32x4 Vn_[2][2], Vc_[2][2];
#define CH_Q(n) ((n) < 4 ? 256 + 4 * b + (dir ? 3 - (n) : (n)) : 64 * b + (dir ? 63 - ((n) - 4) : (n) - 4))
#define CH_ISSUE(n, bufi) do { const int q_ = CH_Q(n); const size_t it2_ = (size_t)(q_ * 8 + h) * 2 + dir; \
            for (int f = wave; f < 61; f += 8) { const unsigned char* src_; \
                if (f < 48) { const int seg_ = f < 16 ? 1 : (f < 32 ? 0 : 2); src_ = ws + WS_QKV + dn_frag_off(q_, h, seg_, f & 15, lane); } \
                else if (f < 54) src_ = ws + WS_T + (it2_ * 6 + (f - 48)) * 1024 + lane * 16; \
                else if (f < 60) src_ = ws + WS_P + (it2_ * 6 + (f - 54)) * 1024 + lane * 16; \
                else src_ = ws + WS_GC + it2_ * 1024 + lane * 16; \
                __builtin_amdgcn_global_load_lds((const unsigned*)src_, (LAS unsigned*)(F.lds + (bufi) * CH_BUF + f * 1024), 16, 0, 0); } \
            if (wave < 4) { const u32x4* vp_ = (const u32x4*)(ws + WS_VC + ((size_t)((q_ * 8 + h) * 4 + dvq) * 2) * 2048 + lane * 32); \
                Vn_[0][0] = vp_[0]; Vn_[0][1] = vp_[1]; Vn_[1][0] = vp_[128]; Vn_[1][1] = vp_[129]; } } while (0)
        CH_ISSUE(0, 0);
        for (int n = 0; n < 68; ++n) {
            const int buf = n & 1;
            asm volatile("s_waitcnt vmcnt(0)" ::: "memory");
            __syncthreads();
            Vc_[0][0] = Vn_[0][0]; Vc_[0][1] = Vn_[0][1]; Vc_[1][0] = Vn_[1][0]; Vc_[1][1] = Vn_[1][1];
            if (n + 1 < 68) CH_ISSUE(n + 1, buf ^ 1);
            if (wave < 4) {
                const LAS unsigned char* B = F.lds + buf * CH_BUF;
#define CH_FRAG(f) (*(const LAS bf16x8*)(B + (f) * 1024 + lane * 16))
                const LAS float* gcp = (const LAS float*)(B + 60 * 1024); const float G = gcp[128];
                f32x16 KS[2], QS[2];
#pragma unroll
                for (int mt = 0; mt < 2; ++mt)
#pragma unroll
                    for (int i = 0; i < 16; ++i) { KS[mt][i] = 0.f; QS[mt][i] = 0.f; }
                {
                    bf16x8 Sb[4][2];
#pragma unroll
                    for (int t = 0; t < 4; ++t) { Sb[t][0] = pack8(S[t], 0); Sb[t][1] = pack8(S[t], 1); }
#pragma unroll
                    for (int mt = 0; mt < 2; ++mt)
#pragma unroll
                        for (int t = 0; t < 4; ++t)
#pragma unroll
                            for (int s = 0; s < 2; ++s) { KS[mt] = MFMA32(CH_FRAG((mt * 4 + t) * 2 + s), Sb[t][s], KS[mt]); QS[mt] = MFMA32(CH_FRAG(16 + (mt * 4 + t) * 2 + s), Sb[t][s], QS[mt]); }
                }
#pragma unroll
                for (int mt = 0; mt < 2; ++mt)
#pragma unroll
                    for (int g4 = 0; g4 < 4; ++g4) { const f32x4 gv = *(const LAS f32x4*)(gcp + 32 * mt + 8 * g4 + 4 * hh), bv = *(const LAS f32x4*)(gcp + 64 + 32 * mt + 8 * g4 + 4 * hh);
                        const unsigned w0 = Vc_[mt][g4 >> 1][(g4 & 1) * 2], w1 = Vc_[mt][g4 >> 1][(g4 & 1) * 2 + 1]; const float vv[4] = {bflo(w0), bfhi(w0), bflo(w1), bfhi(w1)};
#pragma unroll
                        for (int i = 0; i < 4; ++i) { const float eg = fexp_(gv[i]); KS[mt][4 * g4 + i] = bv[i] * (vv[i] - eg * KS[mt][4 * g4 + i]); QS[mt][4 * g4 + i] *= eg; } }
                f32x16 VN[2];
#pragma unroll
                for (int mt = 0; mt < 2; ++mt)
#pragma unroll
                    for (int i = 0; i < 16; ++i) VN[mt][i] = 0.f;
                {
                    bf16x8 Rb[2][2];
#pragma unroll
                    for (int mt = 0; mt < 2; ++mt) { Rb[mt][0] = pack8(KS[mt], 0); Rb[mt][1] = pack8(KS[mt], 1); }
#pragma unroll
                    for (int s = 0; s < 2; ++s) { VN[0] = MFMA32(CH_FRAG(48 + s), Rb[0][s], VN[0]); VN[1] = MFMA32(CH_FRAG(50 + s), Rb[1][s], VN[1]); }
                    if (dir == 0) {
#pragma unroll
                        for (int s = 0; s < 2; ++s) VN[1] = MFMA32(CH_FRAG(52 + s), Rb[0][s], VN[1]);
                    } else {
#pragma unroll
                        for (int s = 0; s < 2; ++s) VN[0] = MFMA32(CH_FRAG(52 + s), Rb[1][s], VN[0]);
                    }
                }
                {
                    bf16x8 Vb[2][2];
#pragma unroll
                    for (int mt = 0; mt < 2; ++mt) { Vb[mt][0] = pack8(VN[mt], 0); Vb[mt][1] = pack8(VN[mt], 1); }
#pragma unroll
                    for (int s = 0; s < 2; ++s) { QS[0] = MFMA32(CH_FRAG(54 + s), Vb[0][s], QS[0]); QS[1] = MFMA32(CH_FRAG(56 + s), Vb[1][s], QS[1]); }
                    if (dir == 0) {
#pragma unroll
                        for (int s = 0; s < 2; ++s) QS[1] = MFMA32(CH_FRAG(58 + s), Vb[0][s], QS[1]);
                    } else {
#pragma unroll
                        for (int s = 0; s < 2; ++s) QS[0] = MFMA32(CH_FRAG(58 + s), Vb[1][s], QS[0]);
                    }
                }
                if (n >= 4) {
                    const int c = dir ? 63 - (n - 4) : n - 4; float* ob = O + ((size_t)b * SEQ + c) * D + h * 128 + dvq * 32 + (lane & 31);
#pragma unroll
                    for (int mt = 0; mt < 2; ++mt)
#pragma unroll
                        for (int reg = 0; reg < 16; ++reg) atomicAdd(ob + (size_t)(32 * mt + crow(reg, hh)) * 64 * D, QS[mt][reg]);
                }
                {
                    bf16x8 Wb[2][2];
#pragma unroll
                    for (int mt = 0; mt < 2; ++mt) {
#pragma unroll
                        for (int g4 = 0; g4 < 4; ++g4) { const f32x4 gv = *(const LAS f32x4*)(gcp + 32 * mt + 8 * g4 + 4 * hh);
#pragma unroll
                            for (int i = 0; i < 4; ++i) VN[mt][4 * g4 + i] *= fexp_(G - gv[i]); }
                        Wb[mt][0] = pack8(VN[mt], 0); Wb[mt][1] = pack8(VN[mt], 1); }
                    const float eG = fexp_(G);
#pragma unroll
                    for (int t = 0; t < 4; ++t) {
#pragma unroll
                        for (int i = 0; i < 16; ++i) S[t][i] *= eG;
#pragma unroll
                        for (int mt = 0; mt < 2; ++mt)
#pragma unroll
                            for (int s = 0; s < 2; ++s) S[t] = MFMA32(CH_FRAG(32 + (t * 2 + mt) * 2 + s), Wb[mt][s], S[t]);
                    }
                }
#undef CH_FRAG
            }
        }
#undef CH_ISSUE
#undef CH_Q
        asm volatile("s_waitcnt vmcnt(0)" ::: "memory");
        __syncthreads();
    }
}
__device__ __forceinline__ void p_dn_ro(const Frame& F, const float* O, const bf16_t* Z, const float* gn, bf16_t* RO) {
    const int gw = F.vcu * NWAVES + F.wave, NGW = F.G * NWAVES;
    for (int r = gw; r < ML; r += NGW) {
        const int s = r & (SEQ - 1), sr = (r & ~(SEQ - 1)) + ((s & 63) << 6) + (s >> 6);
        const f32x4* o4 = (const f32x4*)(O + (size_t)r * D + F.lane * 16);
        f32x4 v[4]; float ss = 0.f;
#pragma unroll
        for (int j = 0; j < 4; ++j) { v[j] = o4[j]; ss += (v[j].x * v[j].x + v[j].y * v[j].y) + (v[j].z * v[j].z + v[j].w * v[j].w); }
        ss += __shfl_xor(ss, 1); ss += __shfl_xor(ss, 2); ss += __shfl_xor(ss, 4);
        const float rstd = 1.0f / sqrtf(ss * (1.0f / 128.0f) + EPS);
        const u32x4* z4 = (const u32x4*)(Z + (size_t)sr * D + F.lane * 16);
        const f32x4* g4 = (const f32x4*)(gn + (F.lane & 7) * 16);
        u32x4 ov[2];
#pragma unroll
        for (int hh = 0; hh < 2; ++hh) { const u32x4 zw = z4[hh]; const f32x4 a = v[2 * hh] * rstd * g4[2 * hh], c = v[2 * hh + 1] * rstd * g4[2 * hh + 1];
            ov[hh].x = pk2(a.x * siluf_(bflo(zw.x)), a.y * siluf_(bfhi(zw.x))); ov[hh].y = pk2(a.z * siluf_(bflo(zw.y)), a.w * siluf_(bfhi(zw.y)));
            ov[hh].z = pk2(c.x * siluf_(bflo(zw.z)), c.y * siluf_(bfhi(zw.z))); ov[hh].w = pk2(c.z * siluf_(bflo(zw.w)), c.w * siluf_(bfhi(zw.w))); }
        u32x4* op = (u32x4*)(RO + (size_t)r * D + F.lane * 16); op[0] = ov[0]; op[1] = ov[1];
    }
}

constexpr int N_PHASES = 27;
__global__ void __launch_bounds__(NWAVES * 64, 2) trunk_fwd(Args args) {
    extern __shared__ __attribute__((aligned(16))) unsigned char lds_raw[];
    Frame F;
    F.lds = (LAS unsigned char*)lds_raw;
    F.tid = threadIdx.x; F.lane = F.tid & 63; F.wave = __builtin_amdgcn_readfirstlane(F.tid >> 6);
    F.G = gridDim.x; { const int bx = blockIdx.x; F.vcu = (F.G % 8 == 0) ? (bx % 8) * (F.G / 8) + bx / 8 : bx; }
    unsigned char* ws = args.ws;
    unsigned* ctl = (unsigned*)(ws + WS_CTL);
    for (int u = F.tid; u < (LDS_BYTES - LDSCTL_OFF) / 4; u += NWAVES * 64) ((LAS unsigned*)(F.lds + LDSCTL_OFF))[u] = 0u;
    __syncthreads();
    XcdBarrier bar; bar.bar = ctl + CW_BAR; bar.x = 0; bar.st = nullptr;
    if (!MK_PER_PHASE) bar = xcd_barrier_post(ctl + CW_BAR, (volatile LAS unsigned*)(F.lds + MISC_OFF) + 8);
    const int lo = args.ph_lo, hi = args.ph_hi;
#ifndef MK_PHMASK
#define MK_PHMASK 0xffffffffu
#endif
#define IN(k) ((((unsigned)MK_PHMASK >> (k)) & 1u) && lo <= (k) && (k) < hi)
#ifndef MK_REPMASK
#define MK_REPMASK 0u
#endif
#define REP(k) ((((unsigned)MK_REPMASK >> (k)) & 1u) ? 2 : 1)
#define SEAM(k) do { if (IN(k) && IN((k) + 1)) xcd_barrier(bar); } while (0)

    float* MOD = (float*)(ws + WS_MOD);
    float* XL = args.out; float* XC = (float*)(ws + WS_XC);
    bf16_t* XN = (bf16_t*)(ws + WS_XN); bf16_t* HB = (bf16_t*)(ws + WS_H);
    const float* g_sub = args.in[6];
    const int bid = (int)blockIdx.x;

#define PH_FFN1(k, w, MROWS) if (IN(k)) { pg8::Gemm g{XN, (const bf16_t*)(ws + WS_W1 + (((w) + 1) & 3) * W1_SZ), MROWS, 2 * DFF, D, D, 0}; pg8::StaticOrder S; S.init(MROWS, 2 * DFF, F.G, bid, REP(k)); \
        pg8::EpiSwiglu E{HB}; pg8::gemm_phase<pg8::EpiSwiglu, pg8::StaticOrder>(F.lds, g, S, E); } SEAM(k);
#define PH_FFN2(k, w, MROWS, BL, BC, GATE) if (IN(k)) { pg8::Gemm g{HB, (const bf16_t*)(ws + WS_W2 + (w) * W2_SZ), MROWS, D, DFF, DFF, 0}; pg8::StaticOrder S; S.init(MROWS, D, F.G, bid, REP(k)); \
        pg8::EpiResid E{BL, BC, XL, XC, GATE, 0.5f}; pg8::gemm_phase<pg8::EpiResid, pg8::StaticOrder>(F.lds, g, S, E); } SEAM(k);
#define PH_NORM(k, SRCL, SRCC, NROWS, l, sub) if (IN(k)) { for (int rp = 0; rp < REP(k); ++rp) p_norm(F, SRCL, SRCC, NROWS, g_sub + ((l) * 3 + (sub)) * D, MOD + (size_t)(l) * MODL + (sub) * 3 * D, XN); } SEAM(k);

    if (IN(0)) { p_prologue(F, args); } SEAM(0);
    PH_NORM(1, args.in[0], args.in[2], MT, 0, 0)
    PH_FFN1(2, 0, MT)
    PH_FFN2(3, 0, MT, args.in[0], args.in[2], MOD + 0 * MODL + 2 * D)
    PH_NORM(4, XL, XC, MT, 0, 1)
    if (IN(5)) { pg8::Gemm g{XN, (const bf16_t*)(ws + WS_WLIN), MT, 2048, D, D, 0}; pg8::StaticOrder S; S.init(MT, 2048, F.G, bid, REP(5));
        pg8::EpiBf16 E{(bf16_t*)(ws + WS_Y), D, D, (size_t)(WS_UP - WS_Y) / 2}; pg8::gemm_phase<pg8::EpiBf16, pg8::StaticOrder>(F.lds, g, S, E); } SEAM(5);
    if (IN(6)) { p_lru_conv(F, (const bf16_t*)(ws + WS_UP), args.in[10], args.in[11], (bf16_t*)(ws + WS_U)); } SEAM(6);
    if (IN(7)) { pg8::Gemm g{(const bf16_t*)(ws + WS_U), (const bf16_t*)(ws + WS_WLG), MT, 4096, 256, D, 4}; pg8::StaticOrder S; S.init(MT, 4096, F.G, bid, REP(7));
        pg8::EpiGates<0> E{(const bf16_t*)(ws + WS_U), (const bf16_t*)(ws + WS_Y), XN, args.in[13], (const float*)(ws + WS_SP8), (float*)(ws + WS_AGGA), (float*)(ws + WS_AGGB), (const float*)(ws + WS_CARRY)};
        pg8::gemm_phase<pg8::EpiGates<0>, pg8::StaticOrder>(F.lds, g, S, E); } SEAM(7);
    if (IN(8)) { p_lru_carry(F, (const float*)(ws + WS_AGGA), (const float*)(ws + WS_AGGB), (float*)(ws + WS_CARRY)); } SEAM(8);
    if (IN(9)) { pg8::Gemm g{(const bf16_t*)(ws + WS_U), (const bf16_t*)(ws + WS_WLG), MT, 4096, 256, D, 4}; pg8::StaticOrder S; S.init(MT, 4096, F.G, bid, REP(9));
        pg8::EpiGates<1> E{(const bf16_t*)(ws + WS_U), (const bf16_t*)(ws + WS_Y), XN, args.in[13], (const float*)(ws + WS_SP8), (float*)(ws + WS_AGGA), (float*)(ws + WS_AGGB), (const float*)(ws + WS_CARRY)};
        pg8::gemm_phase<pg8::EpiGates<1>, pg8::StaticOrder>(F.lds, g, S, E); } SEAM(9);
    if (IN(10)) { pg8::Gemm g{XN, (const bf16_t*)(ws + WS_WLO), MT, D, D, D, 0}; pg8::StaticOrder S; S.init(MT, D, F.G, bid, REP(10));
        pg8::EpiResid E{XL, XC, XL, XC, MOD + 0 * MODL + 5 * D, 1.0f}; pg8::gemm_phase<pg8::EpiResid, pg8::StaticOrder>(F.lds, g, S, E); } SEAM(10);
    PH_NORM(11, XL, XC, MT, 0, 2)
    PH_FFN1(12, 1, MT)
    PH_FFN2(13, 1, MT, XL, XC, MOD + 0 * MODL + 8 * D)
    PH_NORM(14, XL, XC, MT, 1, 0)
    PH_FFN1(15, 2, MT)
    PH_FFN2(16, 2, MT, XL, XC, MOD + 1 * MODL + 2 * D)
    PH_NORM(17, XL, XC, MT, 1, 1)
    if (IN(18)) { pg8::Gemm g{XN, (const bf16_t*)(ws + WS_WDIN), MT, DNPP, D, D, 0}; pg8::StaticOrder S; S.init(MT, DNPP, F.G, bid, REP(18));
        pg8::EpiDnIn E{(bf16_t*)(ws + WS_QKV), (bf16_t*)(ws + WS_Z), (float*)(ws + WS_AB), (bf16_t*)(ws + WS_HALO)}; pg8::gemm_phase<pg8::EpiDnIn, pg8::StaticOrder>(F.lds, g, S, E); } SEAM(18);
    if (IN(19)) { p_dn_prep(F, ws, args.in[17], args.in[18], args.in[19]); } SEAM(19);
    if (IN(20)) { p_dn_chain(F, ws, (float*)(ws + WS_O)); } SEAM(20);
    if (IN(21)) { p_dn_ro(F, (const float*)(ws + WS_O), (const bf16_t*)(ws + WS_Z), args.in[20], (bf16_t*)(ws + WS_RO2)); } SEAM(21);
    if (IN(22)) { pg8::Gemm g{(const bf16_t*)(ws + WS_RO2), (const bf16_t*)(ws + WS_WDO), ML, D, D, D, 0}; pg8::StaticOrder S; S.init(ML, D, F.G, bid, REP(22));
        pg8::EpiResid E{XL, XC, XL, XC, MOD + 1 * MODL + 5 * D, 1.0f}; pg8::gemm_phase<pg8::EpiResid, pg8::StaticOrder>(F.lds, g, S, E); } SEAM(22);
    PH_NORM(23, XL, XC, ML, 1, 2)
    PH_FFN1(24, 3, ML)
    PH_FFN2(25, 3, ML, XL, XC, MOD + 1 * MODL + 8 * D)
    if (IN(26)) { p_final(F, XL, args.in[22]); }
#undef IN
#undef SEAM
#undef PH_FFN1
#undef PH_FFN2
#undef PH_NORM
}

extern "C" void kernel_launch(void* const* d_in, const int* in_sizes, int n_in, void* d_out, int out_size, void* d_ws, size_t ws_size, hipStream_t stream) {
    static int grid = 0;
    if (grid == 0) {
        if (n_in != 23 || in_sizes[0] != ML * D || out_size != ML * D || ws_size < WS_END) { fprintf(stderr, "kernel_launch: unexpected problem shape (n_in %d, in0 %d, out %d, ws %zu); nothing launched\n", n_in, n_in > 0 ? in_sizes[0] : -1, out_size, ws_size); grid = -1; return; }
        int dev = 0, cus = 0;
        if (hipGetDevice(&dev) != hipSuccess || hipDeviceGetAttribute(&cus, hipDeviceAttributeMultiprocessorCount, dev) != hipSuccess) { grid = -1; return; }
        if (hipFuncSetAttribute((const void*)trunk_fwd, hipFuncAttributeMaxDynamicSharedMemorySize, LDS_BYTES) != hipSuccess) { fprintf(stderr, "kernel_launch: hipFuncSetAttribute failed\n"); grid = -1; return; }
        (void)hipGetLastError();
        grid = cus;
    }
    if (grid < 0) return;
    if (hipMemsetAsync((char*)d_ws + WS_CTL, 0, CTL_ZERO_BYTES, stream) != hipSuccess) return;
    Args a{};
    for (int i = 0; i < 23; ++i) a.in[i] = (const float*)d_in[i];
    a.out = (float*)d_out; a.ws = (unsigned char*)d_ws;
#if MK_PER_PHASE
    for (int p = 0; p < N_PHASES; ++p) { a.ph_lo = p; a.ph_hi = p + 1; hipLaunchKernelGGL(trunk_fwd, dim3(grid), dim3(NWAVES * 64), LDS_BYTES, stream, a); }
#else
    a.ph_lo = 0; a.ph_hi = N_PHASES;
    hipLaunchKernelGGL(trunk_fwd, dim3(grid), dim3(NWAVES * 64), LDS_BYTES, stream, a);
#endif
}
```

Before: 2.977 ms.

## Split-K context residual GEMMs, DPP scan, bf16 DeltaNet output, misc micro-opts

Residual-output GEMMs (FFN2 and the LRU out-projection) now tile the small context rows as split-K units whose partial sums go to a scratch buffer, and the following norm phase reduces them. This balances the tail of those phases across workgroups. The LRU gate scan replaces shuffles with DPP row-shift updates. The DeltaNet chain output moves to bf16, which drops the fp32 zero-fill. Several activations switch to fast exp/rcp, and a few harness repeat knobs are added. The changes add extra partial-sum traffic and reduce precision in the DeltaNet output.

```diff
diff --git a/kernel.hip b/kernel.hip
--- a/kernel.hip
+++ b/kernel.hip
@@ -31,6 +31,7 @@
 constexpr size_t WS_XC = 87 * MiB;
 constexpr size_t WS_XN = 91 * MiB;
 constexpr size_t WS_H = 125 * MiB;
+constexpr size_t WS_PART = 240 * MiB;
 constexpr size_t WS_Y = 125 * MiB, WS_UP = 159 * MiB, WS_U = 193 * MiB, WS_AGGA = 227 * MiB, WS_AGGB = 230 * MiB, WS_CARRY = 233 * MiB;
 constexpr size_t WS_Z = 13 * MiB;
 constexpr size_t WS_GC = 48 * MiB;
@@ -44,10 +45,10 @@
 static_assert(WS_W1 + 4 * W1_SZ <= WS_W2 && WS_W2 + 4 * W2_SZ <= WS_WLIN && WS_WDIN + (size_t)DNPP * D * 2 <= WS_WDO, "weights map");
 static_assert(WS_XN + (size_t)MT * D * 2 <= WS_H && WS_H + (size_t)MT * DFF * 2 <= WS_AGGA, "activation map");
 static_assert(WS_Z >= WS_W1 + W1_SZ && WS_Z + (size_t)MT * D * 2 <= WS_GC && WS_GC + (size_t)4352 * 1024 <= WS_HALO && WS_HALO + (size_t)NQ * 3 * 3072 * 2 <= WS_W2 + 3 * W2_SZ, "DeltaNet records over dead weights");
-static_assert(WS_O + (size_t)ML * D * 4 <= WS_QKV && WS_QKV + (size_t)MT * 3072 * 2 <= WS_VC && WS_VC + (size_t)2176 * 16384 <= WS_T && WS_T + (size_t)4352 * 6144 <= WS_P && WS_P + (size_t)4352 * 6144 <= WS_AB && WS_AB + (size_t)MT * 32 * 4 <= WS_END, "DeltaNet map");
+static_assert(WS_O + (size_t)2 * ML * D * 2 <= WS_QKV && WS_QKV + (size_t)MT * 3072 * 2 <= WS_VC && WS_VC + (size_t)2176 * 16384 <= WS_T && WS_T + (size_t)4352 * 6144 <= WS_P && WS_P + (size_t)4352 * 6144 <= WS_AB && WS_AB + (size_t)MT * 32 * 4 <= WS_END, "DeltaNet map");
 constexpr int CW_BAR = 4096;
 
-constexpr int RING_BYTES = 131072, LDSCTL_OFF = RING_BYTES, MISC_OFF = LDSCTL_OFF + 320, LDS_BYTES = 147456;
+constexpr int RING_BYTES = 131072, LDS_BYTES = 147456, LDSCTL_OFF = LDS_BYTES - 1024, MISC_OFF = LDSCTL_OFF + 320;
 constexpr int NWAVES = 8;
 
 #define RLX_AGENT __ATOMIC_RELAXED, __HIP_MEMORY_SCOPE_AGENT
@@ -63,6 +64,7 @@
 __device__ __forceinline__ float fsigmoid_(float x) { return __builtin_amdgcn_rcpf(1.0f + fexp_(-x)); }
 __device__ __forceinline__ float fgelu_tanh(float x) { const float z = 0.7978845608028654f * (x + 0.044715f * x * x * x); const float t = 1.0f - 2.0f * __builtin_amdgcn_rcpf(1.0f + fexp_(2.0f * z)); return 0.5f * x * (1.0f + t); }
 __device__ __forceinline__ float gelu_tanh(float x) { const float t = tanhf(0.7978845608028654f * (x + 0.044715f * x * x * x)); return 0.5f * x * (1.0f + t); }
+template <int CTRL> __device__ __forceinline__ float dpp_keep(float v, float keep) { return __builtin_bit_cast(float, __builtin_amdgcn_update_dpp(__builtin_bit_cast(int, keep), __builtin_bit_cast(int, v), CTRL, 0xf, 0xf, false)); }
 __device__ __forceinline__ float wave_sum(float v) {
 #pragma unroll
     for (int o = 1; o < 64; o <<= 1) v += __shfl_xor(v, o);
@@ -75,8 +77,8 @@
 __host__ __device__ __forceinline__ void stage_rc(int b, int& R, int& C) { const int st = b / 1024, sb = b % 1024, swz = sb ^ (((sb >> 9) & 1) << 5); R = (st >> 1) * 16 + swz / 64; C = (st & 1) * 32 + (swz % 64) / 2; }
 __host__ __device__ __forceinline__ int perm32(int rho) { const int n = rho >> 4, i = rho & 15; return 8 * (i >> 2) + 4 * n + (i & 3); }
 
-struct Unit { int pm, pn, r; };
-struct Gemm { const bf16_t* A; const bf16_t* Bt; int M, N, K, lda, hdiv; };
+struct Unit { int pm, pn, r, kb, nt, at; };
+struct Gemm { const bf16_t* A; const bf16_t* Bt; int M, N, K, lda, hdiv, ldb; };
 
 struct StaticOrder {
     int nM, nN, nwg, G, c, rep;
@@ -84,7 +86,7 @@
     __host__ __device__ bool next(int i, Unit& u) const {
         const int nc = c < nwg ? (nwg - c + G - 1) / G : 0;
         if (i >= nc * rep) return false;
-        u.r = i / nc; const long L = (long)(i % nc) * G + c;
+        u.r = i / nc; u.kb = 0; u.nt = 0; u.at = 0; const long L = (long)(i % nc) * G + c;
         int wgid = (int)L; { const int q = nwg / NXCD, r = nwg % NXCD, xcd = wgid % NXCD, off = wgid / NXCD; wgid = (xcd < r ? xcd * (q + 1) : r * (q + 1) + (xcd - r) * q) + off; }
         const int nig = WGM * nN, gid = wgid / nig, fm = gid * WGM, gsz = (nM - fm) < WGM ? (nM - fm) : WGM;
         u.pm = fm + ((wgid % nig) % gsz); u.pn = (wgid % nig) / gsz; return true;
@@ -93,18 +95,35 @@
     __device__ __forceinline__ void done(const Unit&) const {}
 };
 
+struct ResidOrder {
+    int nlat, nsub, sk, G, c, rep;
+    __host__ __device__ void init(int M, int K, int G_, int c_, int rep_ = 1) { nlat = (ML / BM) * (D / BM); sk = K / 256; nsub = M > ML ? 16 * sk : 0; G = G_; c = c_; rep = rep_; }
+    __host__ __device__ bool next(int i, Unit& u) const {
+        const int tot = nlat + nsub, nc = c < tot ? (tot - c + G - 1) / G : 0;
+        if (i >= nc * rep) return false;
+        const int L = (i % nc) * G + c;
+        if (L < nlat) { int wgid = L; { const int q = nlat / NXCD, r = nlat % NXCD, xcd = wgid % NXCD, off = wgid / NXCD; wgid = (xcd < r ? xcd * (q + 1) : r * (q + 1) + (xcd - r) * q) + off; }
+            const int nM = ML / BM, nN = D / BM, nig = WGM * nN, gid = wgid / nig, fm = gid * WGM, gsz = (nM - fm) < WGM ? (nM - fm) : WGM;
+            u.pm = fm + ((wgid % nig) % gsz); u.pn = (wgid % nig) / gsz; u.r = i / nc; u.kb = 0; u.nt = 0; u.at = 0; return true; }
+        const int j = L - nlat, tile = j / sk, sl = j % sk;
+        u.pm = ML / BM + (tile >> 2); u.pn = tile & 3; u.r = i / nc; u.kb = sl * 256; u.nt = 4; u.at = 1; return true;
+    }
+    __device__ __forceinline__ void a_ready(const Unit&) const {}
+    __device__ __forceinline__ void done(const Unit&) const {}
+};
+
 __device__ __forceinline__ unsigned cvt_pk_bf16(float lo, float hi) { unsigned r; asm volatile("v_cvt_pk_bf16_f32 %0, %1, %2" : "=v"(r) : "v"(lo), "v"(hi)); return r; }
 
 template <class Epi, class Sched, bool ALIGN_EPI = true, bool SP2 = true>
 __device__ __forceinline__ void gemm_phase(LAS unsigned char* lds, const Gemm g, const Sched& S, const Epi& E) {
     const int tid = threadIdx.x, wid = __builtin_amdgcn_readfirstlane(tid >> 6), lane = tid & 63, wr = wid >> 2, wc = wid & 3, fr = lane & 15, fq = lane >> 4;
-    const int K = g.K, nt = K / BK, lda = g.lda;
+    const int K = g.K, lda = g.lda, ldb = g.ldb;
     unsigned voffA[2], voffB[2];
 #pragma unroll
     for (int i = 0; i < 2; ++i) { int R, C; stage_rc(tid * 16 + i * 8192, R, C); const int Rb = Epi::PERM ? ((R & ~31) + perm32(R & 31)) : R;
-        voffA[i] = (unsigned)(R * lda + C) * 2u; voffB[i] = (unsigned)(Rb * K + C) * 2u; }
+        voffA[i] = (unsigned)(R * lda + C) * 2u; voffB[i] = (unsigned)(Rb * ldb + C) * 2u; }
     const size_t kstep = (size_t)(BK * 2);
-    const size_t hstepA = (size_t)HALF * lda * 2, hstepB = (size_t)HALF * K * 2;
+    const size_t hstepA = (size_t)HALF * lda * 2, hstepB = (size_t)HALF * ldb * 2;
     const size_t tstepA = 2 * hstepA, tstepB = 2 * hstepB;
     const unsigned ldsw = (unsigned)wid * 1024u;
     const int aoff = lds_byte(wr * 64 + fr, fq * 8), boff = lds_byte(wc * 32 + fr, fq * 8);
@@ -120,7 +139,8 @@
 #define PG8_WAIT_L(n) asm volatile("s_waitcnt lgkmcnt(" #n ")" ::: "memory")
 #define PG8_BAR __builtin_amdgcn_s_barrier()
 #define PG8_SCHED __builtin_amdgcn_sched_barrier(0)
-#define PG8_ABASE(u) ((const char*)g.A + (size_t)(u).pm * tstepA + (g.hdiv ? (size_t)((u).pn / g.hdiv) * (size_t)K * 2 : (size_t)0))
+#define PG8_ABASE(u) ((const char*)g.A + (size_t)(u).pm * tstepA + (g.hdiv ? (size_t)((u).pn / g.hdiv) * (size_t)K * 2 : (size_t)0) + (size_t)(u).kb * 2)
+#define PG8_BBASE(u) ((const char*)g.Bt + (size_t)(u).pn * tstepB + (size_t)(u).kb * 2)
     Unit cur, nxt; int ui = 0;
     if (!S.next(0, cur)) return;
     f32x4 acc[2][2][4][2];
@@ -133,7 +153,7 @@
 #pragma unroll
                 for (int n = 0; n < 2; ++n) acc[a][b][m][n] = (f32x4){0.f, 0.f, 0.f, 0.f};
     bf16x8 At[4][2], B0[2][2], B1[2][2];
-    const char* cA = PG8_ABASE(cur); const char* cB = (const char*)g.Bt + (size_t)cur.pn * tstepB;
+    const char* cA = PG8_ABASE(cur); const char* cB = PG8_BBASE(cur); int nt = cur.nt ? cur.nt : K / BK;
     S.a_ready(cur);
     if constexpr (SP2) {
         PG8_STAGE(PG8_SB(0, 0), cB, voffB); PG8_STAGE(PG8_SB(0, 1), cB + hstepB, voffB); PG8_STAGE(PG8_SA(0, 0), cA, voffA); PG8_STAGE(PG8_SA(0, 1), cA + hstepA, voffA);
@@ -150,7 +170,7 @@
     }
     for (;;) {
         const bool has_next = S.next(ui + 1, nxt);
-        const char* nA = has_next ? PG8_ABASE(nxt) : cA; const char* nB = has_next ? (const char*)g.Bt + (size_t)nxt.pn * tstepB : cB;
+        const char* nA = has_next ? PG8_ABASE(nxt) : cA; const char* nB = has_next ? PG8_BBASE(nxt) : cB;
         for (int t = 0; t < nt; t += 2) {
             const bool last = (t == nt - 2);
             const char* a1 = cA + (size_t)(t + 1) * kstep;
@@ -196,7 +216,7 @@
                 for (int m = 0; m < 4; ++m)
 #pragma unroll
                     for (int n = 0; n < 2; ++n) acc[a][b][m][n] = (f32x4){0.f, 0.f, 0.f, 0.f};
-        cur = nxt; cA = nA; cB = nB; ++ui;
+        cur = nxt; cA = nA; cB = nB; ++ui; nt = cur.nt ? cur.nt : K / BK;
         if constexpr (ALIGN_EPI) { if (wr == 1) PG8_BAR; }
     }
     PG8_WAIT_V(0);
@@ -213,6 +233,7 @@
 #undef PG8_BAR
 #undef PG8_SCHED
 #undef PG8_ABASE
+#undef PG8_BBASE
 }
 
 struct EpiBf16 {
@@ -251,7 +272,7 @@
 };
 struct EpiResid {
     static constexpr bool PERM = false;
-    const float* base_lat; const float* base_ctx; float* out_lat; float* out_ctx; const float* gate; float gs;
+    const float* base_lat; const float* base_ctx; float* out_lat; float* out_ctx; const float* gate; float gs; float* part;
     __device__ __forceinline__ void operator()(const f32x4 (&acc)[2][2][4][2], const Unit& u, int wr, int wc, int fr, int fq) const {
         const bool lat = u.pm < ML / BM; const int set = lat ? (u.pm >> 4) : 4;
         const float* bp = lat ? base_lat + (size_t)u.pm * BM * D : base_ctx + (size_t)(u.pm - ML / BM) * BM * D;
@@ -261,7 +282,7 @@
 #pragma unroll
         for (int bj = 0; bj < 2; ++bj)
 #pragma unroll
-            for (int n = 0; n < 2; ++n) gv[bj][n] = *(const f32x4*)(gate + (size_t)set * 9 * D + col0 + bj * HALF + n * 16) * (u.r ? 0.f : gs);
+            for (int n = 0; n < 2; ++n) gv[bj][n] = *(const f32x4*)(gate + (size_t)set * 9 * D + col0 + bj * HALF + n * 16) * ((u.r && !u.at) ? 0.f : gs);
 #pragma unroll
         for (int ai = 0; ai < 2; ++ai)
 #pragma unroll
@@ -269,7 +290,9 @@
 #pragma unroll
                 for (int bj = 0; bj < 2; ++bj)
 #pragma unroll
-                    for (int n = 0; n < 2; ++n) { const f32x4 bs = *(const f32x4*)(bp + off + bj * HALF + n * 16); *(f32x4*)(op + off + bj * HALF + n * 16) = bs + gv[bj][n] * acc[ai][bj][m][n]; }
+                    for (int n = 0; n < 2; ++n) {
+                        if (u.at) { *(f32x4*)(part + (size_t)(u.kb >> 8) * MC * D + (size_t)(u.pm - ML / BM) * BM * D + off + bj * HALF + n * 16) = gv[bj][n] * acc[ai][bj][m][n]; }
+                        else { const f32x4 bs = *(const f32x4*)(bp + off + bj * HALF + n * 16); *(f32x4*)(op + off + bj * HALF + n * 16) = bs + gv[bj][n] * acc[ai][bj][m][n]; } }
                 if (m & 1) asm volatile("" ::: "memory"); }
     }
 };
@@ -324,17 +347,12 @@
 #pragma unroll
                     for (int i = 0; i < 4; ++i) { const float rg = fsigmoid_(pr[i]), ig = fsigmoid_(pi[i]); const float la = -sp8[i] * rg;
                         a[i] = fexp_(la); b[i] = __builtin_amdgcn_sqrtf(fmaxf(1.0f - a[i] * a[i], 0.f)) * ig * uv[i]; }
-#pragma unroll
-                    for (int d = 1; d < 16; d <<= 1) {
-                        f32x4 ap, bp; bool ok;
-                        if (dir == 0) { ok = fr >= d;
-#pragma unroll
-                            for (int i = 0; i < 4; ++i) { ap[i] = __shfl_up(a[i], d, 16); bp[i] = __shfl_up(b[i], d, 16); } }
-                        else { ok = fr + d < 16;
-#pragma unroll
-                            for (int i = 0; i < 4; ++i) { ap[i] = __shfl_down(a[i], d, 16); bp[i] = __shfl_down(b[i], d, 16); } }
-                        if (ok) { b = a * bp + b; a = a * ap; }
-                    }
+#define GS_STEP(dd) do { f32x4 ap, bp; _Pragma("unroll") for (int i = 0; i < 4; ++i) { \
+                        if (dir == 0) { ap[i] = dpp_keep<0x110 + (dd)>(a[i], 1.0f); bp[i] = dpp_keep<0x110 + (dd)>(b[i], 0.0f); } \
+                        else          { ap[i] = dpp_keep<0x100 + (dd)>(a[i], 1.0f); bp[i] = dpp_keep<0x100 + (dd)>(b[i], 0.0f); } } \
+                        b = a * bp + b; a = a * ap; } while (0)
+                    GS_STEP(1); GS_STEP(2); GS_STEP(4); GS_STEP(8);
+#undef GS_STEP
                     f32x4 at, bt;
 #pragma unroll
                     for (int i = 0; i < 4; ++i) { at[i] = __shfl(a[i], dir == 0 ? 15 : 0, 16); bt[i] = __shfl(b[i], dir == 0 ? 15 : 0, 16); }
@@ -437,12 +455,13 @@
     LDS_WAIT(); asm volatile("" ::: "memory");
 }
 
-__device__ __forceinline__ void p_prologue(const Frame& F, const Args& a) {
+__device__ __forceinline__ void p_prologue(const Frame& F, const Args& a, int reps) {
     unsigned char* ws = a.ws;
     LAS float* scr = (LAS float*)(F.lds + F.wave * 16384);
     const int gw = F.vcu * NWAVES + F.wave, NGW = F.G * NWAVES;
     constexpr int I_W1 = (D / 64) * (2 * DFF / 32), I_W2 = (DFF / 64) * (D / 32), I_LIN = (D / 64) * (2048 / 32), I_LG = (256 / 64) * (256 / 32), I_SQ = (D / 64) * (D / 32), I_DIN = (D / 64) * (DNP / 32);
     constexpr int NITEMS = 4 * I_W1 + 4 * I_W2 + I_LIN + 16 * I_LG + I_SQ + I_DIN + I_SQ;
+    for (int rp_ = 0; rp_ < reps; ++rp_)
     for (int it = gw; it < NITEMS; it += NGW) {
         int r = it;
         if (r < 4 * I_W1) { const int w = r / I_W1; transpose_item(a.in[7] + (size_t)w * D * 2 * DFF, 2 * DFF, r % I_W1, 2 * DFF / 32, (bf16_t*)(ws + WS_W1 + ((w + 1) & 3) * W1_SZ), D, scr, F.lane, MapW1()); continue; } r -= 4 * I_W1;
@@ -472,7 +491,7 @@
     }
 }
 
-__device__ __forceinline__ void p_norm(const Frame& F, const float* xl, const float* xc, int nrows, const float* g, const float* mod, bf16_t* XN) {
+__device__ __forceinline__ void p_norm(const Frame& F, const float* xl, const float* xc, int nrows, const float* g, const float* mod, bf16_t* XN, const float* part, int nparts, float* xc_out) {
     const int gw = F.vcu * NWAVES + F.wave, NGW = F.G * NWAVES;
     for (int r = gw; r < nrows; r += NGW) {
         const float* src = r < ML ? xl + (size_t)r * D : xc + (size_t)(r - ML) * D; const int set = r < ML ? (r >> 12) : 4;
@@ -480,7 +499,17 @@
         const f32x4* sh4 = (const f32x4*)(mod + (size_t)set * 9 * D) + F.lane; const f32x4* sc4 = (const f32x4*)(mod + (size_t)set * 9 * D + D) + F.lane;
         f32x4 v[4]; float ss = 0.f;
 #pragma unroll
-        for (int j = 0; j < 4; ++j) { v[j] = x4[64 * j]; ss += (v[j].x * v[j].x + v[j].y * v[j].y) + (v[j].z * v[j].z + v[j].w * v[j].w); }
+        for (int j = 0; j < 4; ++j) v[j] = x4[64 * j];
+        if (r >= ML && nparts > 0) {
+            for (int p = 0; p < nparts; ++p) { const f32x4* p4 = (const f32x4*)(part + (size_t)p * MC * D + (size_t)(r - ML) * D) + F.lane;
+#pragma unroll
+                for (int j = 0; j < 4; ++j) v[j] = v[j] + p4[64 * j]; }
+            f32x4* o4 = (f32x4*)(xc_out + (size_t)(r - ML) * D) + F.lane;
+#pragma unroll
+            for (int j = 0; j < 4; ++j) o4[64 * j] = v[j];
+        }
+#pragma unroll
+        for (int j = 0; j < 4; ++j) ss += (v[j].x * v[j].x + v[j].y * v[j].y) + (v[j].z * v[j].z + v[j].w * v[j].w);
         const float rstd = 1.0f / sqrtf(wave_sum(ss) * (1.0f / D) + EPS);
         u32x2* o8 = (u32x2*)(XN + (size_t)r * D) + F.lane;
 #pragma unroll
@@ -543,7 +572,6 @@
 __device__ __forceinline__ void p_dn_prep(const Frame& F, unsigned char* ws, const float* cw, const float* a_log, const float* dt_bias) {
     bf16_t* QKV = (bf16_t*)(ws + WS_QKV); const bf16_t* HALO = (const bf16_t*)(ws + WS_HALO); const float* AB = (const float*)(ws + WS_AB);
     const int tid = F.tid, lane = F.lane, wave = F.wave;
-    { const size_t gt = (size_t)F.vcu * (NWAVES * 64) + tid, GT = (size_t)F.G * NWAVES * 64; u32x4* p = (u32x4*)(ws + WS_O); const size_t n = (size_t)ML * D * 4 / 16; for (size_t i = gt; i < n; i += GT) p[i] = (u32x4){0u, 0u, 0u, 0u}; }
     LAS bf16_t* Ks = (LAS bf16_t*)(F.lds + PL_KS); LAS bf16_t* Qs = (LAS bf16_t*)(F.lds + PL_QS); LAS bf16_t* Vs = (LAS bf16_t*)(F.lds + PL_VS);
     LAS float* Ap = (LAS float*)(F.lds + PL_AP); LAS float* KKs = (LAS float*)(F.lds + PL_KK); LAS float* QKs = (LAS float*)(F.lds + PL_QK);
     LAS bf16_t* Ts = (LAS bf16_t*)(F.lds + PL_TS); LAS float* gcb = (LAS float*)(F.lds + PL_GC); LAS float* betab = (LAS float*)(F.lds + PL_BETA); LAS float* Gs = (LAS float*)(F.lds + PL_G);
@@ -575,7 +603,7 @@
                 }
                 float ss = 0.f;
 #pragma unroll
-                for (int i = 0; i < 16; ++i) { x[i] = siluf_(x[i]); ss += x[i] * x[i]; }
+                for (int i = 0; i < 16; ++i) { x[i] = x[i] * fsigmoid_(x[i]); ss += x[i] * x[i]; }
                 float sc = 1.0f;
                 if (seg < 2) { ss += __shfl_xor(ss, 1); ss += __shfl_xor(ss, 2); ss += __shfl_xor(ss, 4); sc = (seg == 0 ? 0.08838834764831845f : 1.0f) / sqrtf(ss + EPS); }
                 u32x4 o0, o1;
@@ -648,12 +676,11 @@
             const LAS float* Arow = Ap + wave * 4096; float Tc[64];
 #pragma unroll
             for (int i = 0; i < 64; ++i) {
-                float acc = (i == lane) ? 1.f : 0.f;
+                f32x4 av = {(i == lane) ? 1.f : 0.f, 0.f, 0.f, 0.f};
 #pragma unroll
                 for (int j4 = 0; j4 < (i + 3) / 4; ++j4) { const f32x4 a = *(const LAS f32x4*)(Arow + i * 64 + 4 * j4);
-#pragma unroll
-                    for (int jj = 0; jj < 4; ++jj) if (4 * j4 + jj < i) acc -= a[jj] * Tc[4 * j4 + jj]; }
-                Tc[i] = acc;
+                    av[0] -= a[0] * Tc[4 * j4]; if (4 * j4 + 1 < i) av[1] -= a[1] * Tc[4 * j4 + 1]; if (4 * j4 + 2 < i) av[2] -= a[2] * Tc[4 * j4 + 2]; if (4 * j4 + 3 < i) av[3] -= a[3] * Tc[4 * j4 + 3]; }
+                Tc[i] = (av[0] + av[1]) + (av[2] + av[3]);
             }
             const int m = wave ? 63 - lane : lane;
 #pragma unroll
@@ -673,7 +700,7 @@
 }
 
 constexpr int CH_BUF = 62464;
-__device__ __forceinline__ void p_dn_chain(const Frame& F, const unsigned char* ws, float* O) {
+template <int VAR> __device__ __forceinline__ void p_dn_chain(const Frame& F, const unsigned char* ws, bf16_t* O) {
     const int lane = F.lane, wave = F.wave, hh = lane >> 5;
     for (int item = blockIdx.x; item < 64; item += F.G) {
         const int b = item >> 4, h = (item >> 1) & 7, dir = item & 1, dvq = wave & 3;
@@ -685,40 +712,44 @@
         u32x4 Vn_[2][2], Vc_[2][2];
 #define CH_Q(n) ((n) < 4 ? 256 + 4 * b + (dir ? 3 - (n) : (n)) : 64 * b + (dir ? 63 - ((n) - 4) : (n) - 4))
 #define CH_ISSUE(n, bufi) do { const int q_ = CH_Q(n); const size_t it2_ = (size_t)(q_ * 8 + h) * 2 + dir; \
-            for (int f = wave; f < 61; f += 8) { const unsigned char* src_; \
-                if (f < 48) { const int seg_ = f < 16 ? 1 : (f < 32 ? 0 : 2); src_ = ws + WS_QKV + dn_frag_off(q_, h, seg_, f & 15, lane); } \
-                else if (f < 54) src_ = ws + WS_T + (it2_ * 6 + (f - 48)) * 1024 + lane * 16; \
-                else if (f < 60) src_ = ws + WS_P + (it2_ * 6 + (f - 54)) * 1024 + lane * 16; \
-                else src_ = ws + WS_GC + it2_ * 1024 + lane * 16; \
-                __builtin_amdgcn_global_load_lds((const unsigned*)src_, (LAS unsigned*)(F.lds + (bufi) * CH_BUF + f * 1024), 16, 0, 0); } \
-            if (wave < 4) { const u32x4* vp_ = (const u32x4*)(ws + WS_VC + ((size_t)((q_ * 8 + h) * 4 + dvq) * 2) * 2048 + lane * 32); \
-                Vn_[0][0] = vp_[0]; Vn_[0][1] = vp_[1]; Vn_[1][0] = vp_[128]; Vn_[1][1] = vp_[129]; } } while (0)
+            for (int f = wave; f < 61; f += 8) { const unsigned char* srcu_; unsigned lo_; \
+                if (f < 48) { const int seg_ = f < 16 ? 1 : (f < 32 ? 0 : 2); srcu_ = ws + WS_QKV + ((size_t)(64 * q_ + 4 * (f & 15)) * 3072 + seg_ * 1024 + h * 128) * 2; lo_ = lane_qkv; } \
+                else if (f < 54) { srcu_ = ws + WS_T + (it2_ * 6 + (f - 48)) * 1024; lo_ = lane16; } \
+                else if (f < 60) { srcu_ = ws + WS_P + (it2_ * 6 + (f - 54)) * 1024; lo_ = lane16; } \
+                else { srcu_ = ws + WS_GC + it2_ * 1024; lo_ = lane16; } \
+                __builtin_amdgcn_global_load_lds((const unsigned*)(srcu_ + lo_), (LAS unsigned*)(F.lds + (bufi) * CH_BUF + f * 1024), 16, 0, 0); } \
+            if (wave < 4) { const unsigned char* vu_ = ws + WS_VC + ((size_t)((q_ * 8 + h) * 4 + dvq) * 2) * 2048; \
+                Vn_[0][0] = *(const u32x4*)(vu_ + lane32); Vn_[0][1] = *(const u32x4*)(vu_ + lane32 + 16); Vn_[1][0] = *(const u32x4*)(vu_ + lane32 + 2048); Vn_[1][1] = *(const u32x4*)(vu_ + lane32 + 2064); } } while (0)
+        const unsigned lane_qkv = (unsigned)((lane >> 4) * 6144 + (lane & 15) * 16), lane16 = (unsigned)lane * 16u, lane32 = (unsigned)lane * 32u;
         CH_ISSUE(0, 0);
         for (int n = 0; n < 68; ++n) {
             const int buf = n & 1;
             asm volatile("s_waitcnt vmcnt(0)" ::: "memory");
             __syncthreads();
             Vc_[0][0] = Vn_[0][0]; Vc_[0][1] = Vn_[0][1]; Vc_[1][0] = Vn_[1][0]; Vc_[1][1] = Vn_[1][1];
-            if (n + 1 < 68) CH_ISSUE(n + 1, buf ^ 1);
-            if (wave < 4) {
+            if (n + 1 < 68 && !(VAR & 2)) CH_ISSUE(n + 1, buf ^ 1);
+            if (wave < 4 && !(VAR & 4)) {
                 const LAS unsigned char* B = F.lds + buf * CH_BUF;
 #define CH_FRAG(f) (*(const LAS bf16x8*)(B + (f) * 1024 + lane * 16))
+#define CH_EA(i) ((((((i) >> 2) & 1) * 4 + ((i) >> 3)) * 2 + (((i) >> 1) & 1)) + (((i) & 1) ? 16 : 0))
+#define CH_E(i) ((i) < 32 ? CH_EA(i) : ((i) < 44 ? 48 + ((i) - 32) : 32 + ((i) - 44)))
+#define CH_LD(i) do { if ((i) < 60) ring[(i) % 4] = CH_FRAG(CH_E(i)); } while (0)
+                bf16x8 ring[4];
+#pragma unroll
+                for (int i = 0; i < 4; ++i) CH_LD(i);
                 const LAS float* gcp = (const LAS float*)(B + 60 * 1024); const float G = gcp[128];
                 f32x16 KS[2], QS[2];
 #pragma unroll
                 for (int mt = 0; mt < 2; ++mt)
 #pragma unroll
                     for (int i = 0; i < 16; ++i) { KS[mt][i] = 0.f; QS[mt][i] = 0.f; }
-                {
-                    bf16x8 Sb[4][2];
-#pragma unroll
-                    for (int t = 0; t < 4; ++t) { Sb[t][0] = pack8(S[t], 0); Sb[t][1] = pack8(S[t], 1); }
-#pragma unroll
-                    for (int mt = 0; mt < 2; ++mt)
-#pragma unroll
-                        for (int t = 0; t < 4; ++t)
-#pragma unroll
-                            for (int s = 0; s < 2; ++s) { KS[mt] = MFMA32(CH_FRAG((mt * 4 + t) * 2 + s), Sb[t][s], KS[mt]); QS[mt] = MFMA32(CH_FRAG(16 + (mt * 4 + t) * 2 + s), Sb[t][s], QS[mt]); }
+#pragma unroll
+                for (int t = 0; t < 4; ++t) {
+                    bf16x8 Sb[2]; Sb[0] = pack8(S[t], 0); Sb[1] = pack8(S[t], 1);
+#pragma unroll
+                    for (int k = 0; k < 8; ++k) { const int i = 8 * t + k, mt = (k >> 2) & 1, s = (k >> 1) & 1;
+                        if (k & 1) QS[mt] = MFMA32(ring[i % 4], Sb[s], QS[mt]); else KS[mt] = MFMA32(ring[i % 4], Sb[s], KS[mt]);
+                        CH_LD(i + 4); __builtin_amdgcn_sched_barrier(0); }
                 }
 #pragma unroll
                 for (int mt = 0; mt < 2; ++mt)
@@ -737,56 +768,57 @@
 #pragma unroll
                     for (int mt = 0; mt < 2; ++mt) { Rb[mt][0] = pack8(KS[mt], 0); Rb[mt][1] = pack8(KS[mt], 1); }
 #pragma unroll
-                    for (int s = 0; s < 2; ++s) { VN[0] = MFMA32(CH_FRAG(48 + s), Rb[0][s], VN[0]); VN[1] = MFMA32(CH_FRAG(50 + s), Rb[1][s], VN[1]); }
-                    if (dir == 0) {
-#pragma unroll
-                        for (int s = 0; s < 2; ++s) VN[1] = MFMA32(CH_FRAG(52 + s), Rb[0][s], VN[1]);
-                    } else {
-#pragma unroll
-                        for (int s = 0; s < 2; ++s) VN[0] = MFMA32(CH_FRAG(52 + s), Rb[1][s], VN[0]);
-                    }
+                    for (int i = 32; i < 38; ++i) { const int blk = (i - 32) >> 1, s = (i - 32) & 1;
+                        if (blk == 0) VN[0] = MFMA32(ring[i % 4], Rb[0][s], VN[0]);
+                        else if (blk == 1) VN[1] = MFMA32(ring[i % 4], Rb[1][s], VN[1]);
+                        else { if (dir == 0) VN[1] = MFMA32(ring[i % 4], Rb[0][s], VN[1]); else VN[0] = MFMA32(ring[i % 4], Rb[1][s], VN[0]); }
+                        CH_LD(i + 4); __builtin_amdgcn_sched_barrier(0); }
                 }
                 {
                     bf16x8 Vb[2][2];
 #pragma unroll
                     for (int mt = 0; mt < 2; ++mt) { Vb[mt][0] = pack8(VN[mt], 0); Vb[mt][1] = pack8(VN[mt], 1); }
 #pragma unroll
-                    for (int s = 0; s < 2; ++s) { QS[0] = MFMA32(CH_FRAG(54 + s), Vb[0][s], QS[0]); QS[1] = MFMA32(CH_FRAG(56 + s), Vb[1][s], QS[1]); }
-                    if (dir == 0) {
-#pragma unroll
-                        for (int s = 0; s < 2; ++s) QS[1] = MFMA32(CH_FRAG(58 + s), Vb[0][s], QS[1]);
-                    } else {
-#pragma unroll
-                        for (int s = 0; s < 2; ++s) QS[0] = MFMA32(CH_FRAG(58 + s), Vb[1][s], QS[0]);
-                    }
+                    for (int i = 38; i < 44; ++i) { const int blk = (i - 38) >> 1, s = (i - 38) & 1;
+                        if (blk == 0) QS[0] = MFMA32(ring[i % 4], Vb[0][s], QS[0]);
+                        else if (blk == 1) QS[1] = MFMA32(ring[i % 4], Vb[1][s], QS[1]);
+                        else { if (dir == 0) QS[1] = MFMA32(ring[i % 4], Vb[0][s], QS[1]); else QS[0] = MFMA32(ring[i % 4], Vb[1][s], QS[0]); }
+                        CH_LD(i + 4); __builtin_amdgcn_sched_barrier(0); }
                 }
-                if (n >= 4) {
-                    const int c = dir ? 63 - (n - 4) : n - 4; float* ob = O + ((size_t)b * SEQ + c) * D + h * 128 + dvq * 32 + (lane & 31);
+                bf16x8 Wb[2][2];
+#pragma unroll
+                for (int mt = 0; mt < 2; ++mt) {
+#pragma unroll
+                    for (int g4 = 0; g4 < 4; ++g4) { const f32x4 gv = *(const LAS f32x4*)(gcp + 32 * mt + 8 * g4 + 4 * hh);
+#pragma unroll
+                        for (int i = 0; i < 4; ++i) VN[mt][4 * g4 + i] *= fexp_(G - gv[i]); }
+                    Wb[mt][0] = pack8(VN[mt], 0); Wb[mt][1] = pack8(VN[mt], 1); }
+                {
+                    const float eG = fexp_(G);
+#pragma unroll
+                    for (int t = 0; t < 4; ++t)
+#pragma unroll
+                        for (int i = 0; i < 16; ++i) S[t][i] *= eG;
+#pragma unroll
+                    for (int i = 44; i < 60; ++i) { const int j = i - 44, t = j >> 2, mt = (j >> 1) & 1, s = j & 1;
+                        S[t] = MFMA32(ring[i % 4], Wb[mt][s], S[t]);
+                        CH_LD(i + 4); __builtin_amdgcn_sched_barrier(0); }
+                }
+                if (n >= 4 && !(VAR & 1)) {
+                    LAS bf16_t* ot = (LAS bf16_t*)(F.lds + 2 * CH_BUF + wave * 4096);
 #pragma unroll
                     for (int mt = 0; mt < 2; ++mt)
 #pragma unroll
-                        for (int reg = 0; reg < 16; ++reg) atomicAdd(ob + (size_t)(32 * mt + crow(reg, hh)) * 64 * D, QS[mt][reg]);
+                        for (int reg = 0; reg < 16; ++reg) ot[(32 * mt + crow(reg, hh)) * 32 + (lane & 31)] = (bf16_t)f2bf(QS[mt][reg]);
+                    LDS_WAIT();
+                    const int c = dir ? 63 - (n - 4) : n - 4; unsigned char* obu = (unsigned char*)(O + (size_t)dir * ML * D + ((size_t)b * SEQ + c) * D + h * 128 + dvq * 32);
+                    const unsigned olane = (unsigned)((lane & 3) * 16 + (lane >> 2) * (64 * D * 2));
+#pragma unroll
+                    for (int k = 0; k < 4; ++k) { const int tok = (lane >> 2) + 16 * k; const u32x4 w = *(const LAS u32x4*)(ot + tok * 32 + (lane & 3) * 8); *(u32x4*)(obu + olane + (unsigned)k * (16u * 64u * D * 2u)) = w; }
                 }
-                {
-                    bf16x8 Wb[2][2];
-#pragma unroll
-                    for (int mt = 0; mt < 2; ++mt) {
-#pragma unroll
-                        for (int g4 = 0; g4 < 4; ++g4) { const f32x4 gv = *(const LAS f32x4*)(gcp + 32 * mt + 8 * g4 + 4 * hh);
-#pragma unroll
-                            for (int i = 0; i < 4; ++i) VN[mt][4 * g4 + i] *= fexp_(G - gv[i]); }
-                        Wb[mt][0] = pack8(VN[mt], 0); Wb[mt][1] = pack8(VN[mt], 1); }
-                    const float eG = fexp_(G);
-#pragma unroll
-                    for (int t = 0; t < 4; ++t) {
-#pragma unroll
-                        for (int i = 0; i < 16; ++i) S[t][i] *= eG;
-#pragma unroll
-                        for (int mt = 0; mt < 2; ++mt)
-#pragma unroll
-                            for (int s = 0; s < 2; ++s) S[t] = MFMA32(CH_FRAG(32 + (t * 2 + mt) * 2 + s), Wb[mt][s], S[t]);
-                    }
-                }
+#undef CH_LD
+#undef CH_E
+#undef CH_EA
 #undef CH_FRAG
             }
         }
@@ -796,23 +828,27 @@
         __syncthreads();
     }
 }
-__device__ __forceinline__ void p_dn_ro(const Frame& F, const float* O, const bf16_t* Z, const float* gn, bf16_t* RO) {
+__device__ __forceinline__ void p_dn_ro(const Frame& F, const bf16_t* O, const bf16_t* Z, const float* gn, bf16_t* RO) {
     const int gw = F.vcu * NWAVES + F.wave, NGW = F.G * NWAVES;
     for (int r = gw; r < ML; r += NGW) {
         const int s = r & (SEQ - 1), sr = (r & ~(SEQ - 1)) + ((s & 63) << 6) + (s >> 6);
-        const f32x4* o4 = (const f32x4*)(O + (size_t)r * D + F.lane * 16);
-        f32x4 v[4]; float ss = 0.f;
-#pragma unroll
-        for (int j = 0; j < 4; ++j) { v[j] = o4[j]; ss += (v[j].x * v[j].x + v[j].y * v[j].y) + (v[j].z * v[j].z + v[j].w * v[j].w); }
+        const u32x4* of4 = (const u32x4*)(O + (size_t)r * D + F.lane * 16); const u32x4* ob4 = (const u32x4*)(O + (size_t)ML * D + (size_t)r * D + F.lane * 16);
+        float v[16]; float ss = 0.f;
+#pragma unroll
+        for (int j = 0; j < 2; ++j) { const u32x4 a = of4[j], b = ob4[j];
+            v[8 * j + 0] = bflo(a.x) + bflo(b.x); v[8 * j + 1] = bfhi(a.x) + bfhi(b.x); v[8 * j + 2] = bflo(a.y) + bflo(b.y); v[8 * j + 3] = bfhi(a.y) + bfhi(b.y);
+            v[8 * j + 4] = bflo(a.z) + bflo(b.z); v[8 * j + 5] = bfhi(a.z) + bfhi(b.z); v[8 * j + 6] = bflo(a.w) + bflo(b.w); v[8 * j + 7] = bfhi(a.w) + bfhi(b.w); }
+#pragma unroll
+        for (int i = 0; i < 16; ++i) ss += v[i] * v[i];
         ss += __shfl_xor(ss, 1); ss += __shfl_xor(ss, 2); ss += __shfl_xor(ss, 4);
         const float rstd = 1.0f / sqrtf(ss * (1.0f / 128.0f) + EPS);
         const u32x4* z4 = (const u32x4*)(Z + (size_t)sr * D + F.lane * 16);
-        const f32x4* g4 = (const f32x4*)(gn + (F.lane & 7) * 16);
+        const float* g1 = gn + (F.lane & 7) * 16;
         u32x4 ov[2];
 #pragma unroll
-        for (int hh = 0; hh < 2; ++hh) { const u32x4 zw = z4[hh]; const f32x4 a = v[2 * hh] * rstd * g4[2 * hh], c = v[2 * hh + 1] * rstd * g4[2 * hh + 1];
-            ov[hh].x = pk2(a.x * siluf_(bflo(zw.x)), a.y * siluf_(bfhi(zw.x))); ov[hh].y = pk2(a.z * siluf_(bflo(zw.y)), a.w * siluf_(bfhi(zw.y)));
-            ov[hh].z = pk2(c.x * siluf_(bflo(zw.z)), c.y * siluf_(bfhi(zw.z))); ov[hh].w = pk2(c.z * siluf_(bflo(zw.w)), c.w * siluf_(bfhi(zw.w))); }
+        for (int hh = 0; hh < 2; ++hh) { const u32x4 zw = z4[hh]; const float* vv = v + 8 * hh; const float* gg = g1 + 8 * hh;
+            ov[hh].x = pk2(vv[0] * rstd * gg[0] * siluf_(bflo(zw.x)), vv[1] * rstd * gg[1] * siluf_(bfhi(zw.x))); ov[hh].y = pk2(vv[2] * rstd * gg[2] * siluf_(bflo(zw.y)), vv[3] * rstd * gg[3] * siluf_(bfhi(zw.y)));
+            ov[hh].z = pk2(vv[4] * rstd * gg[4] * siluf_(bflo(zw.z)), vv[5] * rstd * gg[5] * siluf_(bfhi(zw.z))); ov[hh].w = pk2(vv[6] * rstd * gg[6] * siluf_(bflo(zw.w)), vv[7] * rstd * gg[7] * siluf_(bfhi(zw.w))); }
         u32x4* op = (u32x4*)(RO + (size_t)r * D + F.lane * 16); op[0] = ov[0]; op[1] = ov[1];
     }
 }
@@ -839,7 +875,10 @@
 #define MK_REPMASK 0u
 #endif
 #define REP(k) ((((unsigned)MK_REPMASK >> (k)) & 1u) ? 2 : 1)
-#define SEAM(k) do { if (IN(k) && IN((k) + 1)) xcd_barrier(bar); } while (0)
+#ifndef MK_BARREP
+#define MK_BARREP 1
+#endif
+#define SEAM(k) do { if (IN(k) && IN((k) + 1)) { for (int br_ = 0; br_ < MK_BARREP; ++br_) xcd_barrier(bar); } } while (0)
 
     float* MOD = (float*)(ws + WS_MOD);
     float* XL = args.out; float* XC = (float*)(ws + WS_XC);
@@ -847,44 +886,47 @@
     const float* g_sub = args.in[6];
     const int bid = (int)blockIdx.x;
 
-#define PH_FFN1(k, w, MROWS) if (IN(k)) { pg8::Gemm g{XN, (const bf16_t*)(ws + WS_W1 + (((w) + 1) & 3) * W1_SZ), MROWS, 2 * DFF, D, D, 0}; pg8::StaticOrder S; S.init(MROWS, 2 * DFF, F.G, bid, REP(k)); \
+#define PH_FFN1(k, w, MROWS) if (IN(k)) { pg8::Gemm g{XN, (const bf16_t*)(ws + WS_W1 + (((w) + 1) & 3) * W1_SZ), MROWS, 2 * DFF, D, D, 0, D}; pg8::StaticOrder S; S.init(MROWS, 2 * DFF, F.G, bid, REP(k)); \
         pg8::EpiSwiglu E{HB}; pg8::gemm_phase<pg8::EpiSwiglu, pg8::StaticOrder>(F.lds, g, S, E); } SEAM(k);
-#define PH_FFN2(k, w, MROWS, BL, BC, GATE) if (IN(k)) { pg8::Gemm g{HB, (const bf16_t*)(ws + WS_W2 + (w) * W2_SZ), MROWS, D, DFF, DFF, 0}; pg8::StaticOrder S; S.init(MROWS, D, F.G, bid, REP(k)); \
-        pg8::EpiResid E{BL, BC, XL, XC, GATE, 0.5f}; pg8::gemm_phase<pg8::EpiResid, pg8::StaticOrder>(F.lds, g, S, E); } SEAM(k);
-#define PH_NORM(k, SRCL, SRCC, NROWS, l, sub) if (IN(k)) { for (int rp = 0; rp < REP(k); ++rp) p_norm(F, SRCL, SRCC, NROWS, g_sub + ((l) * 3 + (sub)) * D, MOD + (size_t)(l) * MODL + (sub) * 3 * D, XN); } SEAM(k);
-
-    if (IN(0)) { p_prologue(F, args); } SEAM(0);
-    PH_NORM(1, args.in[0], args.in[2], MT, 0, 0)
+#define PH_FFN2(k, w, MROWS, BL, BC, GATE) if (IN(k)) { pg8::Gemm g{HB, (const bf16_t*)(ws + WS_W2 + (w) * W2_SZ), MROWS, D, DFF, DFF, 0, DFF}; pg8::ResidOrder S; S.init(MROWS, DFF, F.G, bid, REP(k)); \
+        pg8::EpiResid E{BL, BC, XL, XC, GATE, 0.5f, (float*)(ws + WS_PART)}; pg8::gemm_phase<pg8::EpiResid, pg8::ResidOrder>(F.lds, g, S, E); } SEAM(k);
+#define PH_NORM(k, SRCL, SRCC, NROWS, l, sub, NPARTS) if (IN(k)) { for (int rp = 0; rp < REP(k); ++rp) p_norm(F, SRCL, SRCC, NROWS, g_sub + ((l) * 3 + (sub)) * D, MOD + (size_t)(l) * MODL + (sub) * 3 * D, XN, (const float*)(ws + WS_PART), rp ? 0 : (NPARTS), XC); } SEAM(k);
+
+    if (IN(0)) { p_prologue(F, args, REP(0)); } SEAM(0);
+    PH_NORM(1, args.in[0], args.in[2], MT, 0, 0, 0)
     PH_FFN1(2, 0, MT)
     PH_FFN2(3, 0, MT, args.in[0], args.in[2], MOD + 0 * MODL + 2 * D)
-    PH_NORM(4, XL, XC, MT, 0, 1)
-    if (IN(5)) { pg8::Gemm g{XN, (const bf16_t*)(ws + WS_WLIN), MT, 2048, D, D, 0}; pg8::StaticOrder S; S.init(MT, 2048, F.G, bid, REP(5));
+    PH_NORM(4, XL, args.in[2], MT, 0, 1, 11)
+    if (IN(5)) { pg8::Gemm g{XN, (const bf16_t*)(ws + WS_WLIN), MT, 2048, D, D, 0, D}; pg8::StaticOrder S; S.init(MT, 2048, F.G, bid, REP(5));
         pg8::EpiBf16 E{(bf16_t*)(ws + WS_Y), D, D, (size_t)(WS_UP - WS_Y) / 2}; pg8::gemm_phase<pg8::EpiBf16, pg8::StaticOrder>(F.lds, g, S, E); } SEAM(5);
-    if (IN(6)) { p_lru_conv(F, (const bf16_t*)(ws + WS_UP), args.in[10], args.in[11], (bf16_t*)(ws + WS_U)); } SEAM(6);
-    if (IN(7)) { pg8::Gemm g{(const bf16_t*)(ws + WS_U), (const bf16_t*)(ws + WS_WLG), MT, 4096, 256, D, 4}; pg8::StaticOrder S; S.init(MT, 4096, F.G, bid, REP(7));
+    if (IN(6)) { for (int rp = 0; rp < REP(6); ++rp) p_lru_conv(F, (const bf16_t*)(ws + WS_UP), args.in[10], args.in[11], (bf16_t*)(ws + WS_U)); } SEAM(6);
+    if (IN(7)) { pg8::Gemm g{(const bf16_t*)(ws + WS_U), (const bf16_t*)(ws + WS_WLG), MT, 4096, 256, D, 4, 256}; pg8::StaticOrder S; S.init(MT, 4096, F.G, bid, REP(7));
         pg8::EpiGates<0> E{(const bf16_t*)(ws + WS_U), (const bf16_t*)(ws + WS_Y), XN, args.in[13], (const float*)(ws + WS_SP8), (float*)(ws + WS_AGGA), (float*)(ws + WS_AGGB), (const float*)(ws + WS_CARRY)};
         pg8::gemm_phase<pg8::EpiGates<0>, pg8::StaticOrder>(F.lds, g, S, E); } SEAM(7);
-    if (IN(8)) { p_lru_carry(F, (const float*)(ws + WS_AGGA), (const float*)(ws + WS_AGGB), (float*)(ws + WS_CARRY)); } SEAM(8);
-    if (IN(9)) { pg8::Gemm g{(const bf16_t*)(ws + WS_U), (const bf16_t*)(ws + WS_WLG), MT, 4096, 256, D, 4}; pg8::StaticOrder S; S.init(MT, 4096, F.G, bid, REP(9));
+    if (IN(8)) { for (int rp = 0; rp < REP(8); ++rp) p_lru_carry(F, (const float*)(ws + WS_AGGA), (const float*)(ws + WS_AGGB), (float*)(ws + WS_CARRY)); } SEAM(8);
+    if (IN(9)) { pg8::Gemm g{(const bf16_t*)(ws + WS_U), (const bf16_t*)(ws + WS_WLG), MT, 4096, 256, D, 4, 256}; pg8::StaticOrder S; S.init(MT, 4096, F.G, bid, REP(9));
         pg8::EpiGates<1> E{(const bf16_t*)(ws + WS_U), (const bf16_t*)(ws + WS_Y), XN, args.in[13], (const float*)(ws + WS_SP8), (float*)(ws + WS_AGGA), (float*)(ws + WS_AGGB), (const float*)(ws + WS_CARRY)};
         pg8::gemm_phase<pg8::EpiGates<1>, pg8::StaticOrder>(F.lds, g, S, E); } SEAM(9);
-    if (IN(10)) { pg8::Gemm g{XN, (const bf16_t*)(ws + WS_WLO), MT, D, D, D, 0}; pg8::StaticOrder S; S.init(MT, D, F.G, bid, REP(10));
-        pg8::EpiResid E{XL, XC, XL, XC, MOD + 0 * MODL + 5 * D, 1.0f}; pg8::gemm_phase<pg8::EpiResid, pg8::StaticOrder>(F.lds, g, S, E); } SEAM(10);
-    PH_NORM(11, XL, XC, MT, 0, 2)
+    if (IN(10)) { pg8::Gemm g{XN, (const bf16_t*)(ws + WS_WLO), MT, D, D, D, 0, D}; pg8::ResidOrder S; S.init(MT, D, F.G, bid, REP(10));
+        pg8::EpiResid E{XL, XC, XL, XC, MOD + 0 * MODL + 5 * D, 1.0f, (float*)(ws + WS_PART)}; pg8::gemm_phase<pg8::EpiResid, pg8::ResidOrder>(F.lds, g, S, E); } SEAM(10);
+    PH_NORM(11, XL, XC, MT, 0, 2, 4)
     PH_FFN1(12, 1, MT)
     PH_FFN2(13, 1, MT, XL, XC, MOD + 0 * MODL + 8 * D)
-    PH_NORM(14, XL, XC, MT, 1, 0)
+    PH_NORM(14, XL, XC, MT, 1, 0, 11)
     PH_FFN1(15, 2, MT)
     PH_FFN2(16, 2, MT, XL, XC, MOD + 1 * MODL + 2 * D)
-    PH_NORM(17, XL, XC, MT, 1, 1)
-    if (IN(18)) { pg8::Gemm g{XN, (const bf16_t*)(ws + WS_WDIN), MT, DNPP, D, D, 0}; pg8::StaticOrder S; S.init(MT, DNPP, F.G, bid, REP(18));
+    PH_NORM(17, XL, XC, MT, 1, 1, 11)
+    if (IN(18)) { pg8::Gemm g{XN, (const bf16_t*)(ws + WS_WDIN), MT, DNPP, D, D, 0, D}; pg8::StaticOrder S; S.init(MT, DNPP, F.G, bid, REP(18));
         pg8::EpiDnIn E{(bf16_t*)(ws + WS_QKV), (bf16_t*)(ws + WS_Z), (float*)(ws + WS_AB), (bf16_t*)(ws + WS_HALO)}; pg8::gemm_phase<pg8::EpiDnIn, pg8::StaticOrder>(F.lds, g, S, E); } SEAM(18);
     if (IN(19)) { p_dn_prep(F, ws, args.in[17], args.in[18], args.in[19]); } SEAM(19);
-    if (IN(20)) { p_dn_chain(F, ws, (float*)(ws + WS_O)); } SEAM(20);
-    if (IN(21)) { p_dn_ro(F, (const float*)(ws + WS_O), (const bf16_t*)(ws + WS_Z), args.in[20], (bf16_t*)(ws + WS_RO2)); } SEAM(21);
-    if (IN(22)) { pg8::Gemm g{(const bf16_t*)(ws + WS_RO2), (const bf16_t*)(ws + WS_WDO), ML, D, D, D, 0}; pg8::StaticOrder S; S.init(ML, D, F.G, bid, REP(22));
-        pg8::EpiResid E{XL, XC, XL, XC, MOD + 1 * MODL + 5 * D, 1.0f}; pg8::gemm_phase<pg8::EpiResid, pg8::StaticOrder>(F.lds, g, S, E); } SEAM(22);
-    PH_NORM(23, XL, XC, ML, 1, 2)
+    #ifndef MK_CHVAR
+#define MK_CHVAR 0
+#endif
+    if (IN(20)) { p_dn_chain<0>(F, ws, (bf16_t*)(ws + WS_O)); if (REP(20) > 1) p_dn_chain<MK_CHVAR>(F, ws, (bf16_t*)(ws + WS_O)); } SEAM(20);
+    if (IN(21)) { for (int rp = 0; rp < REP(21); ++rp) p_dn_ro(F, (const bf16_t*)(ws + WS_O), (const bf16_t*)(ws + WS_Z), args.in[20], (bf16_t*)(ws + WS_RO2)); } SEAM(21);
+    if (IN(22)) { pg8::Gemm g{(const bf16_t*)(ws + WS_RO2), (const bf16_t*)(ws + WS_WDO), ML, D, D, D, 0, D}; pg8::StaticOrder S; S.init(ML, D, F.G, bid, REP(22));
+        pg8::EpiResid E{XL, XC, XL, XC, MOD + 1 * MODL + 5 * D, 1.0f, (float*)(ws + WS_PART)}; pg8::gemm_phase<pg8::EpiResid, pg8::StaticOrder>(F.lds, g, S, E); } SEAM(22);
+    PH_NORM(23, XL, XC, ML, 1, 2, 0)
     PH_FFN1(24, 3, ML)
     PH_FFN2(25, 3, ML, XL, XC, MOD + 1 * MODL + 8 * D)
     if (IN(26)) { p_final(F, XL, args.in[22]); }
```

After: 2.839 ms. 4.6% less time.
